# Kernel optimization log

Measured on AMD Instinct MI355X. Metric: run time of the kernel, lower is better.

## Reference

```python
"""Hybrid decoder trunk: DEPTH layers, each with a parallel-branch token mixer and a conv-gated MLP.

Each layer does the following.
  h   = RMSNorm_pre(x)
  One combined projection of h gives q/k/v for differential attention (A), q/k/v for three
  dilated sliding-window head groups (B), and two per-channel sigmoid gates.
  yA  = DiffAttn(h) @ W_A_out ; yB = DilatedMix(h) @ W_B_out
  x   = x + RMSNorm_post( (gA * yA + gB * yB) @ W_mix_out )
  x   = x + RMSNorm_post( ConvGLU(RMSNorm_pre(x)) )
Inputs: x (BATCH, SEQ, D_MODEL) float32; positions (BATCH, SEQ) int32; per-layer parameters stacked on
a leading DEPTH axis.
Output: (BATCH, SEQ, D_MODEL).
"""
import math
import jax, jax.numpy as jnp
from jax import lax
import numpy as np

D_MODEL = 1024
BATCH = 8
SEQ = 4096
DEPTH = 4

A_HEADS = 4
A_QK_DIM = 64
A_V_DIM = 2 * A_QK_DIM
A_WIDTH = A_HEADS * A_V_DIM
B_PAIRS = ((128, 1), (512, 4), (2048, 16))
B_GROUPS = len(B_PAIRS)
B_HEADS = 4
B_HEAD_DIM = 128
B_WIDTH = B_HEADS * B_HEAD_DIM
B_BLOCK = 128
Q_BLOCK = 128
A_Q_COLS = A_HEADS * 2 * A_QK_DIM
A_K_COLS = A_HEADS * 2 * A_QK_DIM
A_V_COLS = A_HEADS * A_V_DIM
B_COLS = B_GROUPS * B_WIDTH
GATE_COLS = 2 * D_MODEL
IN_COLS = A_Q_COLS + A_K_COLS + A_V_COLS + 3 * B_COLS + GATE_COLS
D_FF = 2816
CONV_WIDTH = 3
ROPE_THETA = 10000.0
NORM_EPS = 1e-6


def rms_norm(x, g):
    xf = x.astype(jnp.float32)
    y = xf * lax.rsqrt(jnp.mean(xf * xf, axis=-1, keepdims=True) + NORM_EPS)
    return (y * g.astype(jnp.float32)).astype(x.dtype)


def rope_tables(positions, dim):
    inv = ROPE_THETA ** (-jnp.arange(0, dim, 2, dtype=jnp.float32) / dim)
    ang = positions.astype(jnp.float32)[..., None] * inv
    return jnp.cos(ang)[:, :, None, None, :], jnp.sin(ang)[:, :, None, None, :]


def apply_rope(t, cos, sin):
    tf = t.astype(jnp.float32)
    t1, t2 = jnp.split(tf, 2, axis=-1)
    return jnp.concatenate([t1 * cos - t2 * sin, t2 * cos + t1 * sin], axis=-1).astype(t.dtype)


def diff_attention(q, k, v, lam):
    """q,k: (B,S,H,2,dqk); v: (B,S,H,dv). Causal, (softmax1 - lam*softmax2) @ v, swept in query blocks."""
    b, s, h, _, dqk = q.shape
    nq = s // Q_BLOCK
    scale = dqk ** -0.5
    qb = q.reshape(b, nq, Q_BLOCK, h, 2, dqk).transpose(1, 0, 2, 3, 4, 5)
    kpos = jnp.arange(s)

    def one_block(args):
        qi, i = args
        sc = jnp.einsum('bqhcd,bkhcd->bchqk', qi, k).astype(jnp.float32) * scale
        qpos = i * Q_BLOCK + jnp.arange(Q_BLOCK)
        causal = kpos[None, :] <= qpos[:, None]
        p = jax.nn.softmax(jnp.where(causal, sc, -jnp.inf), axis=-1)
        a = p[:, 0] - lam * p[:, 1]
        return jnp.einsum('bhqk,bkhd->bqhd', a.astype(v.dtype), v)

    o = lax.map(one_block, (qb, jnp.arange(nq)))
    return o.transpose(1, 0, 2, 3, 4).reshape(b, s, h, v.shape[-1])


def dilated_group(q, k, v, window, dil):
    """Causal dilated window attention: query t attends t, t-dil, ..., t-window.
    Keys are gathered by stride via residue classes mod dil; on each subsequence the pattern is a
    band of width window//dil, handled with (previous block, current block) key pairs.
    q,k,v: (B,S,H,D). Returns output (B,S,H,D) and log-sum-exp (B,S,H)."""
    b, s, h, d = q.shape
    L = s // dil
    nwin = window // dil
    nb = -(-L // B_BLOCK)
    Lp = nb * B_BLOCK

    def to_blocks(t):
        t = t.reshape(b, L, dil, h, d).transpose(0, 2, 1, 3, 4)
        t = jnp.pad(t, ((0, 0), (0, 0), (0, Lp - L), (0, 0), (0, 0)))
        return t.reshape(b, dil, nb, B_BLOCK, h, d)

    def with_prev(t):
        prev = jnp.pad(t[:, :, :-1], ((0, 0), (0, 0), (1, 0), (0, 0), (0, 0), (0, 0)))
        return jnp.concatenate([prev, t], axis=3)

    qb, kb, vb = to_blocks(q), to_blocks(k), to_blocks(v)
    kk, vv = with_prev(kb), with_prev(vb)
    sc = jnp.einsum('brnqhd,brnkhd->brnhqk', qb, kk).astype(jnp.float32) * (d ** -0.5)
    qi = jnp.arange(B_BLOCK)[:, None]
    kj = jnp.arange(2 * B_BLOCK)[None, :]
    rel = qi - kj + B_BLOCK
    kabs = jnp.arange(nb)[:, None, None] * B_BLOCK + kj - B_BLOCK
    valid = (rel >= 0) & (rel <= nwin) & (kabs >= 0)
    sc = jnp.where(valid[None, None, :, None], sc, -jnp.inf)
    m = jnp.max(sc, axis=-1, keepdims=True)
    p = jnp.exp(sc - m)
    den = jnp.sum(p, axis=-1, keepdims=True)
    o = jnp.einsum('brnhqk,brnkhd->brnqhd', (p / den).astype(v.dtype), vv)
    lse = (m + jnp.log(den))[..., 0].transpose(0, 1, 2, 4, 3)

    def from_blocks(t):
        t = t.reshape((b, dil, Lp) + t.shape[4:])[:, :, :L]
        t = jnp.moveaxis(t, 1, 2)
        return t.reshape((b, s) + t.shape[3:])

    return from_blocks(o), from_blocks(lse)


def causal_depthwise_conv(u, w, bias):
    """u: (B,S,C); w: (CONV_WIDTH,C), last tap = current position; bias: (C,)."""
    s = u.shape[1]
    up = jnp.pad(u, ((0, 0), (CONV_WIDTH - 1, 0), (0, 0)))
    out = sum(up[:, j:j + s] * w[j] for j in range(CONV_WIDTH))
    return out + bias


def setup_inputs(seed: int = 0) -> dict:
    key = jax.random.key(seed)
    ks = jax.random.split(key, 20)
    f32 = jnp.float32

    def nrm(k, shape, scale):
        return jax.random.normal(k, shape, f32) * scale

    def gain(k, shape):
        return 1.0 + 0.05 * jax.random.normal(k, shape, f32)

    x = jax.random.normal(ks[0], (BATCH, SEQ, D_MODEL), f32)
    offset = jax.random.randint(ks[1], (BATCH, 1), 0, 1024, dtype=jnp.int32)
    positions = (offset + jnp.arange(SEQ, dtype=jnp.int32)[None, :]).astype(jnp.int32)
    return {
        "x": x,
        "positions": positions,
        "pre_mix_g": gain(ks[2], (DEPTH, D_MODEL)),
        "w_in": nrm(ks[3], (DEPTH, D_MODEL, IN_COLS), D_MODEL ** -0.5),
        "diff_lambda": nrm(ks[4], (DEPTH, 4, A_QK_DIM), 0.1),
        "diff_head_g": gain(ks[5], (DEPTH, A_V_DIM)),
        "w_a_out": nrm(ks[6], (DEPTH, A_WIDTH, D_MODEL), A_WIDTH ** -0.5),
        "w_b_out": nrm(ks[7], (DEPTH, B_WIDTH, D_MODEL), B_WIDTH ** -0.5),
        "w_mix_out": nrm(ks[8], (DEPTH, D_MODEL, D_MODEL), D_MODEL ** -0.5),
        "post_mix_g": gain(ks[9], (DEPTH, D_MODEL)),
        "pre_ffn_g": gain(ks[10], (DEPTH, D_MODEL)),
        "w_up": nrm(ks[11], (DEPTH, D_MODEL, 2 * D_FF), D_MODEL ** -0.5),
        "conv_w": nrm(ks[12], (DEPTH, CONV_WIDTH, 2 * D_FF), CONV_WIDTH ** -0.5),
        "conv_b": nrm(ks[13], (DEPTH, 2 * D_FF), 0.01),
        "w_down": nrm(ks[14], (DEPTH, D_FF, D_MODEL), D_FF ** -0.5),
        "post_ffn_g": gain(ks[15], (DEPTH, D_MODEL)),
    }


def reference(x, positions, pre_mix_g, w_in, diff_lambda, diff_head_g, w_a_out, w_b_out,
              w_mix_out, post_mix_g, pre_ffn_g, w_up, conv_w, conv_b, w_down, post_ffn_g):
    b, s, _ = x.shape
    cos_a, sin_a = rope_tables(positions, A_QK_DIM)
    cos_b, sin_b = rope_tables(positions, B_HEAD_DIM)
    split_at = np.cumsum([A_Q_COLS, A_K_COLS, A_V_COLS, B_COLS, B_COLS, B_COLS]).tolist()

    for l in range(DEPTH):
        h = rms_norm(x, pre_mix_g[l])
        proj = h @ w_in[l]
        qa, ka, va, qb, kb, vb, gates = jnp.split(proj, split_at, axis=-1)

        qa = apply_rope(qa.reshape(b, s, A_HEADS, 2, A_QK_DIM), cos_a, sin_a)
        ka = apply_rope(ka.reshape(b, s, A_HEADS, 2, A_QK_DIM), cos_a, sin_a)
        va = va.reshape(b, s, A_HEADS, A_V_DIM)
        lam_init = 0.8 - 0.6 * math.exp(-0.3 * l)
        lv = diff_lambda[l].astype(jnp.float32)
        lam = jnp.exp(jnp.sum(lv[0] * lv[1])) - jnp.exp(jnp.sum(lv[2] * lv[3])) + lam_init
        oa = diff_attention(qa, ka, va, lam)
        oa = rms_norm(oa, diff_head_g[l]) * (1.0 - lam_init)
        ya = oa.reshape(b, s, A_WIDTH) @ w_a_out[l]

        qb = apply_rope(qb.reshape(b, s, B_GROUPS, B_HEADS, B_HEAD_DIM), cos_b, sin_b)
        kb = apply_rope(kb.reshape(b, s, B_GROUPS, B_HEADS, B_HEAD_DIM), cos_b, sin_b)
        vb = vb.reshape(b, s, B_GROUPS, B_HEADS, B_HEAD_DIM)
        outs, lses = [], []
        for g, (window, dil) in enumerate(B_PAIRS):
            o_g, lse_g = dilated_group(qb[:, :, g], kb[:, :, g], vb[:, :, g], window, dil)
            outs.append(o_g)
            lses.append(lse_g)
        wts = jax.nn.softmax(jnp.stack(lses, axis=0), axis=0)
        ob = jnp.einsum('gbsh,gbshd->bshd', wts.astype(x.dtype), jnp.stack(outs, axis=0))
        yb = ob.reshape(b, s, B_WIDTH) @ w_b_out[l]

        g_a, g_b = jnp.split(jax.nn.sigmoid(gates), 2, axis=-1)
        mix = (g_a * ya + g_b * yb) @ w_mix_out[l]
        x = x + rms_norm(mix, post_mix_g[l])

        h = rms_norm(x, pre_ffn_g[l])
        u = causal_depthwise_conv(h @ w_up[l], conv_w[l], conv_b[l])
        gate, val = jnp.split(u, 2, axis=-1)
        y = (jax.nn.gelu(gate, approximate=True) * val) @ w_down[l]
        x = x + rms_norm(y, post_ffn_g[l])
    return x
```

## Files before the change

kernel.hip:

```cpp
#include <hip/hip_runtime.h>
#include <hip/hip_cooperative_groups.h>
#include <cstdio>
#include <cstdint>
namespace cg = cooperative_groups;

#ifndef MK_SINGLE
#define MK_SINGLE 1
#endif

#ifndef MK_ONLY
#define MK_ONLY -1
#endif
#define PH_EN(k) ((MK_ONLY) < 0 || (MK_ONLY) == (k))
#define LAS __attribute__((address_space(3)))
typedef unsigned short bf16_t;
typedef short bf16x8 __attribute__((ext_vector_type(8)));
typedef short s16x4 __attribute__((ext_vector_type(4)));
typedef float f32x4 __attribute__((ext_vector_type(4)));
typedef float f32x2 __attribute__((ext_vector_type(2)));
typedef unsigned u32x4 __attribute__((ext_vector_type(4)));
typedef unsigned u32x2 __attribute__((ext_vector_type(2)));
typedef __bf16 bf2_t __attribute__((ext_vector_type(2)));

constexpr int DM = 1024, NBATCH = 8, SEQ = 4096, DEPTH = 4, NTOK = NBATCH * SEQ, INC = 8192, DFF = 2816, UPC = 2 * DFF;
constexpr float EPS = 1e-6f;
constexpr float LOG2E = 1.4426950408889634f;
constexpr int NPH = 11;
constexpr int LDS_MAIN = 131072;
constexpr int LDS_BYTES = LDS_MAIN + 16;

constexpr size_t W_IN = 0, W_A = W_IN + (size_t)INC * DM * 2, W_B = W_A + (size_t)DM * 512 * 2, W_MIX = W_B + (size_t)DM * 512 * 2,
                 W_UP = W_MIX + (size_t)DM * DM * 2, W_DOWN = W_UP + (size_t)UPC * DM * 2, W_END = W_DOWN + (size_t)DM * DFF * 2;
constexpr size_t WS_BAR = (W_END + 255) & ~(size_t)255;
constexpr size_t WS_BAR_BYTES = 16384;
constexpr size_t WS_HB = WS_BAR + WS_BAR_BYTES;
constexpr size_t WS_CH = WS_HB + (size_t)NTOK * DM * 2;
constexpr size_t PER_TOK = 16896 + 2048 + 5120 + 48;

struct Params {
    const float* x_in; const int* pos; const float* pre_mix_g; const float* w_in; const float* diff_lambda; const float* diff_head_g;
    const float* w_a_out; const float* w_b_out; const float* w_mix_out; const float* post_mix_g; const float* pre_ffn_g;
    const float* w_up; const float* conv_w; const float* conv_b; const float* w_down; const float* post_ffn_g;
    float* out; unsigned char* ws;
    int Mc, nchunk, ph_lo, ph_hi;
};

__device__ __forceinline__ unsigned pack2(float a, float b) { f32x2 v = {a, b}; bf2_t r = __builtin_convertvector(v, bf2_t); return __builtin_bit_cast(unsigned, r); }
__device__ __forceinline__ float bflo(unsigned u) { return __uint_as_float(u << 16); }
__device__ __forceinline__ float bfhi(unsigned u) { return __uint_as_float(u & 0xffff0000u); }
__device__ __forceinline__ int opaque_tid() { int t = threadIdx.x; asm volatile("" : "+v"(t)); return t; }
__device__ __forceinline__ int opaque_bid() { int t = blockIdx.x; asm volatile("" : "+s"(t)); return t; }
__device__ __forceinline__ float wave_sum(float v) {
#pragma unroll
    for (int o = 32; o > 0; o >>= 1) v += __shfl_xor(v, o);
    return v;
}

namespace pg8 {
constexpr int BM = 256, BK = 64, HALF = 128, HTB = HALF * BK * 2, STAGE_BYTES = 8 * HTB, NXCD = 8, WGM = 8;
__device__ __forceinline__ int lds_byte(int r, int c) { const int st = (r >> 4) * 2 + (c >> 5), rr = r & 15, cc = c & 31, ob = rr * 64 + cc * 2; return st * 1024 + (ob ^ (((ob >> 9) & 1) << 5)); }
__device__ __forceinline__ void stage_rc(int b, int& R, int& C) { const int st = b / 1024, sb = b % 1024, swz = sb ^ (((sb >> 9) & 1) << 5); R = (st >> 1) * 16 + swz / 64; C = (st & 1) * 32 + (swz % 64) / 2; }
__device__ __forceinline__ int perm32(int rho) { const int n = rho >> 4, i = rho & 15; return 8 * (i >> 2) + 4 * n + (i & 3); }

struct Unit { int pm, pn; };
struct Gemm { const bf16_t* A; const bf16_t* Bt; int M, N, K, lda; };

struct StaticOrder {
    int nM, nN, nwg, G, c;
    __device__ void init(int M, int N, int G_, int c_) { nM = M / BM; nN = N / BM; nwg = nM * nN; G = G_; c = c_; }
    __device__ bool next(int i, Unit& u) const {
        const long L = (long)i * G + c; if (L >= nwg) return false;
        int wgid = (int)L; { const int q = nwg / NXCD, r = nwg % NXCD, xcd = wgid % NXCD, off = wgid / NXCD; wgid = (xcd < r ? xcd * (q + 1) : r * (q + 1) + (xcd - r) * q) + off; }
        const int nig = WGM * nN, gid = wgid / nig, fm = gid * WGM, gsz = (nM - fm) < WGM ? (nM - fm) : WGM;
        u.pm = fm + ((wgid % nig) % gsz); u.pn = (wgid % nig) / gsz; return true;
    }
};

template <class Epi>
__device__ __forceinline__ void gemm_phase(LAS unsigned char* lds, const Gemm g, const StaticOrder& S, const Epi& E) {
    const int tid = opaque_tid(), wid = __builtin_amdgcn_readfirstlane(tid >> 6), lane = tid & 63, wr = wid >> 2, wc = wid & 3, fr = lane & 15, fq = lane >> 4;
    const int K = g.K, nt = K / BK, lda = g.lda;
    unsigned voffA[2], voffB[2];
#pragma unroll
    for (int i = 0; i < 2; ++i) { int R, C; stage_rc(tid * 16 + i * 8192, R, C); const int Rb = Epi::PERM ? ((R & ~31) + perm32(R & 31)) : R;
        voffA[i] = (unsigned)(R * lda + C) * 2u; voffB[i] = (unsigned)(Rb * K + C) * 2u; }
    const size_t kstep = (size_t)(BK * 2);
    const size_t hstepA = (size_t)HALF * lda * 2, hstepB = (size_t)HALF * K * 2;
    const size_t tstepA = 2 * hstepA, tstepB = 2 * hstepB;
    const unsigned ldsw = (unsigned)wid * 1024u;
    const int aoff = lds_byte(wr * 64 + fr, fq * 8), boff = lds_byte(wc * 32 + fr, fq * 8);
#define PG8_SA(b, h) (((b) * 2 + (h)) * HTB)
#define PG8_SB(b, h) ((4 + (b) * 2 + (h)) * HTB)
#define PG8_STAGE(bufoff, gbase, voff) do { _Pragma("unroll") for (int _i = 0; _i < 2; ++_i) \
        __builtin_amdgcn_global_load_lds((const unsigned*)((const char*)(gbase) + (voff)[_i]), (LAS unsigned*)(lds + (bufoff) + ldsw + _i * 8192), 16, 0, 0); } while (0)
#define PG8_LDA(dst, b, h) do { _Pragma("unroll") for (int m = 0; m < 4; ++m) _Pragma("unroll") for (int k = 0; k < 2; ++k) dst[m][k] = *(const LAS bf16x8*)(lds + PG8_SA(b, h) + aoff + m * 2048 + k * 1024); } while (0)
#define PG8_LDB(dst, b, h) do { _Pragma("unroll") for (int n = 0; n < 2; ++n) _Pragma("unroll") for (int k = 0; k < 2; ++k) dst[n][k] = *(const LAS bf16x8*)(lds + PG8_SB(b, h) + boff + n * 2048 + k * 1024); } while (0)
#define PG8_MMA(ai, bj, At, Bt) do { __builtin_amdgcn_s_setprio(1); _Pragma("unroll") for (int m = 0; m < 4; ++m) _Pragma("unroll") for (int n = 0; n < 2; ++n) _Pragma("unroll") for (int k = 0; k < 2; ++k) \
        acc[ai][bj][m][n] = __builtin_amdgcn_mfma_f32_16x16x32_bf16(Bt[n][k], At[m][k], acc[ai][bj][m][n], 0, 0, 0); __builtin_amdgcn_s_setprio(0); } while (0)
#define PG8_WAIT_V(n) asm volatile("s_waitcnt vmcnt(" #n ")" ::: "memory")
#define PG8_WAIT_L(n) asm volatile("s_waitcnt lgkmcnt(" #n ")" ::: "memory")
#define PG8_BAR __builtin_amdgcn_s_barrier()
#define PG8_SCHED __builtin_amdgcn_sched_barrier(0)
    Unit cur, nxt; int ui = 0;
    if (!S.next(0, cur)) return;
    f32x4 acc[2][2][4][2];
#pragma unroll
    for (int a = 0; a < 2; ++a)
#pragma unroll
        for (int b = 0; b < 2; ++b)
#pragma unroll
            for (int m = 0; m < 4; ++m)
#pragma unroll
                for (int n = 0; n < 2; ++n) acc[a][b][m][n] = (f32x4){0.f, 0.f, 0.f, 0.f};
    bf16x8 At[4][2], B0[2][2], B1[2][2];
    const char* cA = (const char*)g.A + (size_t)cur.pm * tstepA; const char* cB = (const char*)g.Bt + (size_t)cur.pn * tstepB;
    PG8_STAGE(PG8_SB(0, 0), cB, voffB); PG8_STAGE(PG8_SA(0, 0), cA, voffA); PG8_STAGE(PG8_SB(0, 1), cB + hstepB, voffB); PG8_STAGE(PG8_SA(0, 1), cA + hstepA, voffA);
    if (wr == 1) PG8_BAR;
    PG8_WAIT_V(4); PG8_BAR;
    PG8_STAGE(PG8_SB(1, 0), cB + kstep, voffB); PG8_STAGE(PG8_SA(1, 0), cA + kstep, voffA); PG8_STAGE(PG8_SB(1, 1), cB + hstepB + kstep, voffB);
    PG8_WAIT_V(6); PG8_BAR;
    for (;;) {
        const bool has_next = S.next(ui + 1, nxt);
        const char* nA = has_next ? (const char*)g.A + (size_t)nxt.pm * tstepA : cA; const char* nB = has_next ? (const char*)g.Bt + (size_t)nxt.pn * tstepB : cB;
        for (int t = 0; t < nt; t += 2) {
            const bool last = (t == nt - 2);
            const char* a1 = cA + (size_t)(t + 1) * kstep;
            const char* a2 = last ? nA : cA + (size_t)(t + 2) * kstep; const char* b2 = last ? nB : cB + (size_t)(t + 2) * kstep;
            const char* a3 = a2 + kstep; const char* b3 = b2 + kstep;
            PG8_LDB(B0, 0, 0); PG8_SCHED; PG8_LDA(At, 0, 0); PG8_STAGE(PG8_SA(1, 1), a1 + hstepA, voffA);
            PG8_WAIT_L(8); PG8_BAR; PG8_WAIT_L(0); PG8_MMA(0, 0, At, B0); PG8_BAR; PG8_SCHED;
            PG8_LDB(B1, 0, 1); PG8_STAGE(PG8_SB(0, 0), b2, voffB);
            PG8_BAR; PG8_WAIT_L(0); PG8_MMA(0, 1, At, B1); PG8_BAR;
            PG8_LDA(At, 0, 1); PG8_STAGE(PG8_SA(0, 0), a2, voffA);
            PG8_BAR; PG8_WAIT_L(0); PG8_MMA(1, 0, At, B0); PG8_BAR; PG8_SCHED;
            PG8_STAGE(PG8_SB(0, 1), b2 + hstepB, voffB);
            PG8_WAIT_V(6); PG8_BAR; PG8_MMA(1, 1, At, B1); PG8_BAR;
            PG8_LDB(B0, 1, 0); PG8_SCHED; PG8_LDA(At, 1, 0); PG8_STAGE(PG8_SA(0, 1), a2 + hstepA, voffA);
            PG8_WAIT_L(8); PG8_BAR; PG8_WAIT_L(0); PG8_MMA(0, 0, At, B0); PG8_BAR; PG8_SCHED;
            PG8_LDB(B1, 1, 1); PG8_STAGE(PG8_SB(1, 0), b3, voffB);
            PG8_BAR; PG8_WAIT_L(0); PG8_MMA(0, 1, At, B1); PG8_BAR;
            PG8_LDA(At, 1, 1); PG8_STAGE(PG8_SA(1, 0), a3, voffA);
            PG8_BAR; PG8_WAIT_L(0); PG8_MMA(1, 0, At, B0); PG8_BAR; PG8_SCHED;
            PG8_STAGE(PG8_SB(1, 1), b3 + hstepB, voffB);
            PG8_WAIT_V(6); PG8_BAR; PG8_MMA(1, 1, At, B1); PG8_BAR;
        }
        E(acc, cur, wr, wc, fr, fq);
        if (!has_next) break;
#pragma unroll
        for (int a = 0; a < 2; ++a)
#pragma unroll
            for (int b = 0; b < 2; ++b)
#pragma unroll
                for (int m = 0; m < 4; ++m)
#pragma unroll
                    for (int n = 0; n < 2; ++n) acc[a][b][m][n] = (f32x4){0.f, 0.f, 0.f, 0.f};
        cur = nxt; cA = nA; cB = nB; ++ui;
    }
    PG8_WAIT_V(0);
    if (wr == 0) PG8_BAR;
    PG8_BAR;
#undef PG8_SA
#undef PG8_SB
#undef PG8_STAGE
#undef PG8_LDA
#undef PG8_LDB
#undef PG8_MMA
#undef PG8_WAIT_V
#undef PG8_WAIT_L
#undef PG8_BAR
#undef PG8_SCHED
}

struct EpiProj {
    static constexpr bool PERM = true;
    bf16_t* O; const int* pos;
    __device__ __forceinline__ void operator()(const f32x4 (&acc)[2][2][4][2], const Unit& u, int wr, int wc, int fr, int fq) const {
        const int pn = u.pn;
        int type;
        if (pn < 4) type = 1; else if (pn < 6) type = 0; else if (pn < 18) type = 2; else if (pn < 24) type = 0; else type = 3;
        float inv[2][4];
#pragma unroll
        for (int bj = 0; bj < 2; ++bj)
#pragma unroll
            for (int i = 0; i < 4; ++i) inv[bj][i] = 0.f;
        if (type == 1 || type == 2) {
            const int dim = type == 1 ? 64 : 128;
            const float c1 = (type == 1 ? (2.f / 64.f) : (2.f / 128.f)) * 13.287712379549449f;
#pragma unroll
            for (int bj = 0; bj < 2; ++bj) {
                const int col = pn * 256 + bj * 128 + wc * 32 + 8 * fq; const int jf0 = (col & (dim - 1)) >> 1;
#pragma unroll
                for (int i = 0; i < 4; ++i) inv[bj][i] = __builtin_amdgcn_exp2f(-(float)(jf0 + i) * c1 - 2.651496129472319f);
            }
        }
#pragma unroll
        for (int ai = 0; ai < 2; ++ai)
#pragma unroll
            for (int m = 0; m < 4; ++m) {
                const int row = u.pm * 256 + ai * 128 + wr * 64 + m * 16 + fr;
                const float posf = (float)pos[row];
#pragma unroll
                for (int bj = 0; bj < 2; ++bj) {
                    const int col = pn * 256 + bj * 128 + wc * 32 + 8 * fq;
                    f32x4 v0 = acc[ai][bj][m][0], v1 = acc[ai][bj][m][1];
                    float v[8] = {v0[0], v0[1], v0[2], v0[3], v1[0], v1[1], v1[2], v1[3]};
                    if (type == 1 || type == 2) {
#pragma unroll
                        for (int i = 0; i < 4; ++i) {
                            float rev = posf * inv[bj][i]; rev -= __builtin_rintf(rev);
                            const float sn = __builtin_amdgcn_sinf(rev), cs = __builtin_amdgcn_cosf(rev);
                            const float x1 = v[2 * i], x2 = v[2 * i + 1];
                            v[2 * i] = x1 * cs - x2 * sn; v[2 * i + 1] = x2 * cs + x1 * sn;
                        }
                    } else if (type == 3) {
#pragma unroll
                        for (int i = 0; i < 8; ++i) v[i] = __builtin_amdgcn_rcpf(1.f + __builtin_amdgcn_exp2f(-v[i] * LOG2E));
                    }
                    u32x4 o = {pack2(v[0], v[1]), pack2(v[2], v[3]), pack2(v[4], v[5]), pack2(v[6], v[7])};
                    *(u32x4*)(O + (size_t)row * INC + col) = o;
                }
            }
    }
};
struct EpiBf16 {
    static constexpr bool PERM = true;
    bf16_t* O; int ldc;
    __device__ __forceinline__ void operator()(const f32x4 (&acc)[2][2][4][2], const Unit& u, int wr, int wc, int fr, int fq) const {
#pragma unroll
        for (int ai = 0; ai < 2; ++ai)
#pragma unroll
            for (int m = 0; m < 4; ++m) {
                const int row = u.pm * 256 + ai * 128 + wr * 64 + m * 16 + fr;
#pragma unroll
                for (int bj = 0; bj < 2; ++bj) {
                    const int col = u.pn * 256 + bj * 128 + wc * 32 + 8 * fq;
                    f32x4 v0 = acc[ai][bj][m][0], v1 = acc[ai][bj][m][1];
                    u32x4 o = {pack2(v0[0], v0[1]), pack2(v0[2], v0[3]), pack2(v1[0], v1[1]), pack2(v1[2], v1[3])};
                    *(u32x4*)(O + (size_t)row * ldc + col) = o;
                }
            }
    }
};
template <int MODE> struct EpiGate {
    static constexpr bool PERM = true;
    bf16_t* Z; const bf16_t* P; int goff;
    __device__ __forceinline__ void operator()(const f32x4 (&acc)[2][2][4][2], const Unit& u, int wr, int wc, int fr, int fq) const {
#pragma unroll
        for (int ai = 0; ai < 2; ++ai)
#pragma unroll
            for (int m = 0; m < 4; ++m) {
                const int row = u.pm * 256 + ai * 128 + wr * 64 + m * 16 + fr;
#pragma unroll
                for (int bj = 0; bj < 2; ++bj) {
                    const int col = u.pn * 256 + bj * 128 + wc * 32 + 8 * fq;
                    f32x4 v0 = acc[ai][bj][m][0], v1 = acc[ai][bj][m][1];
                    const u32x4 gt = *(const u32x4*)(P + (size_t)row * INC + goff + col);
                    float r[8] = {v0[0] * bflo(gt[0]), v0[1] * bfhi(gt[0]), v0[2] * bflo(gt[1]), v0[3] * bfhi(gt[1]),
                                  v1[0] * bflo(gt[2]), v1[1] * bfhi(gt[2]), v1[2] * bflo(gt[3]), v1[3] * bfhi(gt[3])};
                    u32x4* zp = (u32x4*)(Z + (size_t)row * DM + col);
                    if (MODE == 1) { const u32x4 zo = *zp;
                        r[0] += bflo(zo[0]); r[1] += bfhi(zo[0]); r[2] += bflo(zo[1]); r[3] += bfhi(zo[1]);
                        r[4] += bflo(zo[2]); r[5] += bfhi(zo[2]); r[6] += bflo(zo[3]); r[7] += bfhi(zo[3]); }
                    u32x4 o = {pack2(r[0], r[1]), pack2(r[2], r[3]), pack2(r[4], r[5]), pack2(r[6], r[7])};
                    *zp = o;
                }
            }
    }
};
struct EpiF32 {
    static constexpr bool PERM = false;
    float* C; int ldc;
    __device__ __forceinline__ void operator()(const f32x4 (&acc)[2][2][4][2], const Unit& u, int wr, int wc, int fr, int fq) const {
#pragma unroll
        for (int ai = 0; ai < 2; ++ai)
#pragma unroll
            for (int m = 0; m < 4; ++m) {
                float* rowp = C + (size_t)(u.pm * 256 + ai * 128 + wr * 64 + m * 16 + fr) * ldc + u.pn * 256 + wc * 32 + 4 * fq;
#pragma unroll
                for (int bj = 0; bj < 2; ++bj)
#pragma unroll
                    for (int n = 0; n < 2; ++n) *(f32x4*)(rowp + bj * 128 + n * 16) = acc[ai][bj][m][n];
            }
    }
};
}

__device__ __forceinline__ void convert_matrix(const float* __restrict__ src, bf16_t* __restrict__ dst, int K, int N, int kind, const float* __restrict__ rowg, float rowmul,
                                               int tile0, int ntiles_total_before, int& item, int stride, LAS float* tile) {
    const int nTk = K / 64, nT = (N / 64) * nTk;
    const int tid = opaque_tid();
    while (item < ntiles_total_before + nT) {
        const int t = item - ntiles_total_before; const int tn = t / nTk, tk = t % nTk;
        {
            const int nl = tid & 63, kl0 = tid >> 6; const int ns = tn * 64 + nl;
            int no = ns; float cs = 1.f;
            if (kind == 0) {
                if (ns < 1024) { const int pp = ns & 63; no = (ns & ~63) + (pp & 1) * 32 + (pp >> 1); if (ns < 512) cs = 0.125f * LOG2E; }
                else if (ns >= 1536 && ns < 4608) { const int pp = ns & 127; no = (ns & ~127) + (pp & 1) * 64 + (pp >> 1); if (ns < 3072) cs = 0.08838834764831845f * LOG2E; }
            } else if (kind == 4) { no = (ns & 1) ? DFF + (ns >> 1) : (ns >> 1); }
#pragma unroll
            for (int i = 0; i < 8; ++i) { const int kl = kl0 + 8 * i, k = tk * 64 + kl;
                float v = src[(size_t)k * N + no] * cs;
                if (rowg) v *= rowg[(kind == 1) ? (k & 127) : k] * rowmul;
                tile[kl * 65 + nl] = v; }
        }
        __syncthreads();
        {
            const int kl = tid & 63, nl0 = tid >> 6;
#pragma unroll
            for (int i = 0; i < 8; ++i) { const int nl = nl0 + 8 * i;
                const unsigned pk = pack2(tile[kl * 65 + nl], 0.f);
                dst[(size_t)(tn * 64 + nl) * K + tk * 64 + kl] = (bf16_t)(pk & 0xffffu); }
        }
        __syncthreads();
        item += stride;
    }
    (void)tile0;
}

__device__ void convert_weights(const Params& p, int l, LAS unsigned char* lds) {
    LAS float* tile = (LAS float*)lds;
    unsigned char* ws = p.ws;
    int item = opaque_bid(); const int stride = gridDim.x; int before = 0;
    const float lam_init = 0.8f - 0.6f * __expf(-0.3f * (float)l);
    convert_matrix(p.w_in + (size_t)l * DM * INC, (bf16_t*)(ws + W_IN), DM, INC, 0, p.pre_mix_g + l * DM, 1.f, 0, before, item, stride, tile); before += (INC / 64) * (DM / 64);
    convert_matrix(p.w_a_out + (size_t)l * 512 * DM, (bf16_t*)(ws + W_A), 512, DM, 1, p.diff_head_g + l * 128, 1.f - lam_init, 0, before, item, stride, tile); before += (DM / 64) * (512 / 64);
    convert_matrix(p.w_b_out + (size_t)l * 512 * DM, (bf16_t*)(ws + W_B), 512, DM, 2, nullptr, 1.f, 0, before, item, stride, tile); before += (DM / 64) * (512 / 64);
    convert_matrix(p.w_mix_out + (size_t)l * DM * DM, (bf16_t*)(ws + W_MIX), DM, DM, 2, nullptr, 1.f, 0, before, item, stride, tile); before += (DM / 64) * (DM / 64);
    convert_matrix(p.w_up + (size_t)l * DM * UPC, (bf16_t*)(ws + W_UP), DM, UPC, 4, p.pre_ffn_g + l * DM, 1.f, 0, before, item, stride, tile); before += (UPC / 64) * (DM / 64);
    convert_matrix(p.w_down + (size_t)l * DFF * DM, (bf16_t*)(ws + W_DOWN), DFF, DM, 2, nullptr, 1.f, 0, before, item, stride, tile);
}

__device__ void rowpass(const float* __restrict__ xsrc, const float* __restrict__ add, const float* __restrict__ g, float* __restrict__ xdst, bf16_t* __restrict__ hb, int rows) {
    const int tid = opaque_tid(); const int lane = tid & 63, wv = tid >> 6;
    for (int r = opaque_bid() * 8 + wv; r < rows; r += gridDim.x * 8) {
        f32x4 xv[4];
#pragma unroll
        for (int i = 0; i < 4; ++i) xv[i] = *(const f32x4*)(xsrc + (size_t)r * DM + i * 256 + lane * 4);
        if (add) {
            f32x4 av[4]; float ss = 0.f;
#pragma unroll
            for (int i = 0; i < 4; ++i) { av[i] = *(const f32x4*)(add + (size_t)r * DM + i * 256 + lane * 4); ss += av[i][0] * av[i][0] + av[i][1] * av[i][1] + av[i][2] * av[i][2] + av[i][3] * av[i][3]; }
            ss = wave_sum(ss);
            const float rs = __builtin_amdgcn_rsqf(ss * (1.f / DM) + EPS);
#pragma unroll
            for (int i = 0; i < 4; ++i) { const f32x4 gv = *(const f32x4*)(g + i * 256 + lane * 4);
                xv[i] = xv[i] + av[i] * gv * rs;
                *(f32x4*)(xdst + (size_t)r * DM + i * 256 + lane * 4) = xv[i]; }
        }
        if (hb) {
            float ss = 0.f;
#pragma unroll
            for (int i = 0; i < 4; ++i) ss += xv[i][0] * xv[i][0] + xv[i][1] * xv[i][1] + xv[i][2] * xv[i][2] + xv[i][3] * xv[i][3];
            ss = wave_sum(ss);
            const float rs = __builtin_amdgcn_rsqf(ss * (1.f / DM) + EPS);
#pragma unroll
            for (int i = 0; i < 4; ++i) { u32x2 o = {pack2(xv[i][0] * rs, xv[i][1] * rs), pack2(xv[i][2] * rs, xv[i][3] * rs)};
                *(u32x2*)(hb + (size_t)r * DM + i * 256 + lane * 4) = o; }
        }
    }
}

struct AttnJob {
    const bf16_t* Q; const bf16_t* K; const bf16_t* V;
    int t0, dil, n, jt0, jt1, W;
    bf16_t* O; int ldo; float* lse; float lam;
};
constexpr int KSTR = 272, VSTR = 288, KBYTES = 64 * KSTR, VBYTES = 64 * VSTR, ABUF = KBYTES + VBYTES;

template <int NC>
__device__ __forceinline__ void attn_job(const AttnJob& J, LAS unsigned char* lds) {
    const int tid = opaque_tid(), lane = tid & 63, w = __builtin_amdgcn_readfirstlane(tid >> 6), li = lane & 15, g = lane >> 4;
    const int qidx = J.n * 128 + w * 16 + li;
    const size_t qtok = (size_t)J.t0 + (size_t)J.dil * qidx;
    bf16x8 qf[4];
    { const bf16_t* qp = J.Q + qtok * INC + 8 * g;
#pragma unroll
      for (int f = 0; f < 4; ++f) qf[f] = *(const bf16x8*)(qp + f * 32); }
    f32x4 oacc[NC][8];
#pragma unroll
    for (int c = 0; c < NC; ++c)
#pragma unroll
        for (int d = 0; d < 8; ++d) oacc[c][d] = (f32x4){0.f, 0.f, 0.f, 0.f};
    float mrun[NC], lrun[NC];
#pragma unroll
    for (int c = 0; c < NC; ++c) { mrun[c] = -INFINITY; lrun[c] = 0.f; }

    const int srow = tid >> 4, sch = tid & 15;
    u32x4 kst[2], vst[2];
    auto gload = [&](int j) {
#pragma unroll
        for (int i = 0; i < 2; ++i) { const size_t tok = (size_t)J.t0 + (size_t)J.dil * (64 * j + srow + 32 * i);
            kst[i] = *(const u32x4*)(J.K + tok * INC + sch * 8); vst[i] = *(const u32x4*)(J.V + tok * INC + sch * 8); }
    };
    auto lstore = [&](int b) {
#pragma unroll
        for (int i = 0; i < 2; ++i) { *(LAS u32x4*)(lds + b * ABUF + (srow + 32 * i) * KSTR + sch * 16) = kst[i];
            *(LAS u32x4*)(lds + b * ABUF + KBYTES + (srow + 32 * i) * VSTR + sch * 16) = vst[i]; }
    };
    gload(J.jt0); lstore(0);
    __syncthreads();
    const int qlo = J.n * 128 + w * 16, qhi = qlo + 15;
    for (int j = J.jt0; j < J.jt1; ++j) {
        const int cb = (j - J.jt0) & 1;
        const bool more = (j + 1 < J.jt1);
        if (more) gload(j + 1);
        const int relmax = qhi - 64 * j, relmin = qlo - (64 * j + 63);
        if (relmax >= 0 && relmin <= J.W) {
            const bool needmask = (relmin < 0) || (relmax > J.W);
            LAS unsigned char* kb_ = lds + cb * ABUF; LAS unsigned char* vb_ = kb_ + KBYTES;
            f32x4 sacc[NC][4];
#pragma unroll
            for (int c = 0; c < NC; ++c)
#pragma unroll
                for (int kb = 0; kb < 4; ++kb) sacc[c][kb] = (f32x4){0.f, 0.f, 0.f, 0.f};
#pragma unroll
            for (int kb = 0; kb < 4; ++kb)
#pragma unroll
                for (int f = 0; f < 4; ++f) {
                    const bf16x8 kf = *(const LAS bf16x8*)(kb_ + (kb * 16 + li) * KSTR + (f * 32 + 8 * g) * 2);
                    const int c = (NC == 2) ? (f >> 1) : 0;
                    sacc[c][kb] = __builtin_amdgcn_mfma_f32_16x16x32_bf16(kf, qf[f], sacc[c][kb], 0, 0, 0);
                }
            bf16x8 pf[NC][2];
#pragma unroll
            for (int c = 0; c < NC; ++c) {
                if (needmask) {
#pragma unroll
                    for (int kb = 0; kb < 4; ++kb)
#pragma unroll
                        for (int r = 0; r < 4; ++r) { const int rel = qidx - (64 * j + 16 * kb + 4 * g + r);
                            if (rel < 0 || rel > J.W) sacc[c][kb][r] = -INFINITY; }
                }
                float tm = -INFINITY;
#pragma unroll
                for (int kb = 0; kb < 4; ++kb)
#pragma unroll
                    for (int r = 0; r < 4; ++r) tm = fmaxf(tm, sacc[c][kb][r]);
                tm = fmaxf(tm, __shfl_xor(tm, 16)); tm = fmaxf(tm, __shfl_xor(tm, 32));
                const float mnew = fmaxf(mrun[c], tm);
                const float muse = (mnew == -INFINITY) ? 0.f : mnew;
                const float alpha = __builtin_amdgcn_exp2f(mrun[c] - muse);
                mrun[c] = mnew;
                float ps = 0.f;
                float pv[4][4];
#pragma unroll
                for (int kb = 0; kb < 4; ++kb)
#pragma unroll
                    for (int r = 0; r < 4; ++r) { pv[kb][r] = __builtin_amdgcn_exp2f(sacc[c][kb][r] - muse); ps += pv[kb][r]; }
                lrun[c] = lrun[c] * alpha + ps;
#pragma unroll
                for (int d = 0; d < 8; ++d) oacc[c][d] = oacc[c][d] * alpha;
#pragma unroll
                for (int kk = 0; kk < 2; ++kk) {
                    u32x4 pk = {pack2(pv[2 * kk][0], pv[2 * kk][1]), pack2(pv[2 * kk][2], pv[2 * kk][3]),
                                pack2(pv[2 * kk + 1][0], pv[2 * kk + 1][1]), pack2(pv[2 * kk + 1][2], pv[2 * kk + 1][3])};
                    pf[c][kk] = __builtin_bit_cast(bf16x8, pk);
                }
            }
#pragma unroll
            for (int kk = 0; kk < 2; ++kk)
#pragma unroll
                for (int d = 0; d < 8; ++d) {
                    LAS unsigned char* vp = vb_ + (kk * 32 + 4 * g + (li >> 2)) * VSTR + (li & 3) * 8 + d * 32;
                    const s16x4 lo = __builtin_amdgcn_ds_read_tr16_b64_v4i16((LAS s16x4*)vp);
                    const s16x4 hi = __builtin_amdgcn_ds_read_tr16_b64_v4i16((LAS s16x4*)(vp + 16 * VSTR));
                    const bf16x8 vf = {lo[0], lo[1], lo[2], lo[3], hi[0], hi[1], hi[2], hi[3]};
#pragma unroll
                    for (int c = 0; c < NC; ++c) oacc[c][d] = __builtin_amdgcn_mfma_f32_16x16x32_bf16(vf, pf[c][kk], oacc[c][d], 0, 0, 0);
                }
        }
        if (more) lstore(cb ^ 1);
        __syncthreads();
    }
    float linv[NC];
#pragma unroll
    for (int c = 0; c < NC; ++c) { float l = lrun[c]; l += __shfl_xor(l, 16); l += __shfl_xor(l, 32); lrun[c] = l; linv[c] = 1.f / l; }
    bf16_t* op = J.O + qtok * J.ldo + 4 * g;
    if (NC == 2) {
        float ss = 0.f;
#pragma unroll
        for (int d = 0; d < 8; ++d)
#pragma unroll
            for (int r = 0; r < 4; ++r) { const float v = oacc[0][d][r] * linv[0] - J.lam * oacc[NC - 1][d][r] * linv[NC - 1]; oacc[0][d][r] = v; ss += v * v; }
        ss += __shfl_xor(ss, 16); ss += __shfl_xor(ss, 32);
        const float rs = __builtin_amdgcn_rsqf(ss * (1.f / 128.f) + EPS);
#pragma unroll
        for (int d = 0; d < 8; ++d) { u32x2 o = {pack2(oacc[0][d][0] * rs, oacc[0][d][1] * rs), pack2(oacc[0][d][2] * rs, oacc[0][d][3] * rs)};
            *(u32x2*)(op + 16 * d) = o; }
    } else {
#pragma unroll
        for (int d = 0; d < 8; ++d) { u32x2 o = {pack2(oacc[0][d][0] * linv[0], oacc[0][d][1] * linv[0]), pack2(oacc[0][d][2] * linv[0], oacc[0][d][3] * linv[0])};
            *(u32x2*)(op + 16 * d) = o; }
        if (g == 0) J.lse[qtok * 4] = mrun[0] + __builtin_amdgcn_logf(lrun[0]);
    }
}

__device__ void attn_phase(const Params& p, int l, const bf16_t* proj, bf16_t* oab, bf16_t* og, float* lse, LAS unsigned char* lds) {
    const int nbl = p.Mc / SEQ;
    const int nA = nbl * 4 * 16, nB = nbl * 384;
    float lam;
    { const int lane = opaque_tid() & 63; const float* lv = p.diff_lambda + l * 256;
      const float s1 = wave_sum(lv[lane] * lv[64 + lane]), s2 = wave_sum(lv[128 + lane] * lv[192 + lane]);
      lam = __expf(s1) - __expf(s2) + (0.8f - 0.6f * __expf(-0.3f * (float)l)); }
    for (int it = opaque_bid(); it < nA + nB; it += gridDim.x) {
        if (it < nA) {
            const int bh = it >> 4, pi = it & 15, bl = bh >> 2, h = bh & 3;
            const bf16_t* base = proj + (size_t)bl * SEQ * INC;
            for (int pass = 0; pass < 2; ++pass) {
                AttnJob J; J.Q = base + h * 128; J.K = base + 512 + h * 128; J.V = base + 1024 + h * 128;
                J.t0 = 0; J.dil = 1; J.n = pass == 0 ? 31 - pi : pi; J.jt0 = 0; J.jt1 = 2 * J.n + 2; J.W = 1 << 30;
                J.O = oab + (size_t)bl * SEQ * DM + h * 128; J.ldo = DM; J.lse = nullptr; J.lam = lam;
                attn_job<2>(J, lds);
            }
        } else {
            const int id = it - nA; const int bl = id / 384, rem = id % 384, gi = rem >> 7, h = (rem & 127) >> 5, idx = rem & 31;
            const int dil = 1 << (2 * gi), r = idx & (dil - 1), nblk = idx >> (2 * gi);
            const bf16_t* base = proj + (size_t)bl * SEQ * INC;
            AttnJob J; J.Q = base + 1536 + gi * 512 + h * 128; J.K = base + 3072 + gi * 512 + h * 128; J.V = base + 4608 + gi * 512 + h * 128;
            J.t0 = r; J.dil = dil; J.n = nblk; J.jt0 = nblk == 0 ? 0 : 2 * nblk - 2; J.jt1 = 2 * nblk + 2; J.W = 128;
            J.O = og + ((size_t)gi * p.Mc + (size_t)bl * SEQ) * 512 + h * 128; J.ldo = 512; J.lse = lse + ((size_t)gi * p.Mc + (size_t)bl * SEQ) * 4 + h; J.lam = 0.f;
            attn_job<1>(J, lds);
        }
    }
}

__device__ void combine_phase(const Params& p, const bf16_t* og, const float* lse, bf16_t* oab) {
    const int tid = opaque_tid(); const int lane = tid & 63, wv = tid >> 6, h = lane >> 4;
    const size_t Mc = p.Mc;
    for (int r = opaque_bid() * 8 + wv; r < p.Mc; r += gridDim.x * 8) {
        const float l0 = lse[(size_t)r * 4 + h], l1 = lse[(Mc + r) * 4 + h], l2 = lse[(2 * Mc + r) * 4 + h];
        const float mx = fmaxf(l0, fmaxf(l1, l2));
        float w0 = __builtin_amdgcn_exp2f(l0 - mx), w1 = __builtin_amdgcn_exp2f(l1 - mx), w2 = __builtin_amdgcn_exp2f(l2 - mx);
        const float inv = 1.f / (w0 + w1 + w2); w0 *= inv; w1 *= inv; w2 *= inv;
        const u32x4 a = *(const u32x4*)(og + (size_t)r * 512 + lane * 8), b = *(const u32x4*)(og + (Mc + r) * 512 + lane * 8), c = *(const u32x4*)(og + (2 * Mc + r) * 512 + lane * 8);
        u32x4 o;
#pragma unroll
        for (int i = 0; i < 4; ++i) o[i] = pack2(w0 * bflo(a[i]) + w1 * bflo(b[i]) + w2 * bflo(c[i]), w0 * bfhi(a[i]) + w1 * bfhi(b[i]) + w2 * bfhi(c[i]));
        *(u32x4*)(oab + (size_t)r * DM + 512 + lane * 8) = o;
    }
}

__device__ __forceinline__ float gelu_tanh(float x) {
    const float t = 0.7978845608028654f * (x + 0.044715f * x * x * x);
    return x * __builtin_amdgcn_rcpf(1.f + __builtin_amdgcn_exp2f(-2.f * LOG2E * t));
}
__device__ void convglu_phase(const Params& p, int l, const bf16_t* u, bf16_t* a) {
    const int ncg = DFF / 4; const int nitems = (p.Mc / 16) * ncg;
    const float* cw = p.conv_w + (size_t)l * 3 * UPC; const float* cb = p.conv_b + (size_t)l * UPC;
    for (int item = opaque_bid() * 512 + opaque_tid(); item < nitems; item += gridDim.x * 512) {
        const int cg_ = item % ncg, tg = item / ncg; const int j0 = cg_ * 4, t0 = tg * 16;
        f32x4 wg[3], wv[3];
#pragma unroll
        for (int t = 0; t < 3; ++t) { wg[t] = *(const f32x4*)(cw + t * UPC + j0); wv[t] = *(const f32x4*)(cw + t * UPC + DFF + j0); }
        const f32x4 bg = *(const f32x4*)(cb + j0), bv = *(const f32x4*)(cb + DFF + j0);
        f32x4 g2 = {0.f, 0.f, 0.f, 0.f}, v2 = g2, g1 = g2, v1 = g2;
        if ((t0 & (SEQ - 1)) != 0) {
            const u32x4 r2 = *(const u32x4*)(u + (size_t)(t0 - 2) * UPC + 2 * j0), r1 = *(const u32x4*)(u + (size_t)(t0 - 1) * UPC + 2 * j0);
#pragma unroll
            for (int k = 0; k < 4; ++k) { g2[k] = bflo(r2[k]); v2[k] = bfhi(r2[k]); g1[k] = bflo(r1[k]); v1[k] = bfhi(r1[k]); }
        }
#pragma unroll 4
        for (int i = 0; i < 16; ++i) {
            const u32x4 rc = *(const u32x4*)(u + (size_t)(t0 + i) * UPC + 2 * j0);
            f32x4 g0, v0;
#pragma unroll
            for (int k = 0; k < 4; ++k) { g0[k] = bflo(rc[k]); v0[k] = bfhi(rc[k]); }
            const f32x4 cgv = wg[0] * g2 + wg[1] * g1 + wg[2] * g0 + bg;
            const f32x4 cvv = wv[0] * v2 + wv[1] * v1 + wv[2] * v0 + bv;
            u32x2 o = {pack2(gelu_tanh(cgv[0]) * cvv[0], gelu_tanh(cgv[1]) * cvv[1]), pack2(gelu_tanh(cgv[2]) * cvv[2], gelu_tanh(cgv[3]) * cvv[3])};
            *(u32x2*)(a + (size_t)(t0 + i) * DFF + j0) = o;
            g2 = g1; v2 = v1; g1 = g0; v1 = v0;
        }
    }
}

#define XB_TMO      128
#define XB_XCNT(j)  (256  + 64 * (j))
#define XB_XSUB(j)  (1280 + 64 * (j))
#define XB_XGEN(j)  (2304 + 64 * (j))
#define XB_TOP      3328
#define XB_TOPGEN   3392
#define XCD_BAR_WORDS 3456
#define XB_SPIN_CAP (1u << 22)
__device__ __forceinline__ unsigned xb_ld(unsigned* p)              { return __hip_atomic_load(p, __ATOMIC_RELAXED, __HIP_MEMORY_SCOPE_AGENT); }
__device__ __forceinline__ unsigned xb_add(unsigned* p, unsigned v) { return __hip_atomic_fetch_add(p, v, __ATOMIC_RELAXED, __HIP_MEMORY_SCOPE_AGENT); }
__device__ __forceinline__ unsigned xb_xcc_id() { return (unsigned)__builtin_amdgcn_s_getreg((3 << 11) | 20) & 0xFu; }
#define XB_SPIN(cond, bar) do { unsigned _sp = 0; while (cond) { __builtin_amdgcn_s_sleep(1); \
    if ((++_sp & 255u) == 0u) { if (xb_ld(&(bar)[XB_TMO])) break; if (_sp > XB_SPIN_CAP) { atomicAdd(&(bar)[XB_TMO], 1u); break; } } } } while (0)
struct XcdBarrier { unsigned* bar; unsigned x; volatile LAS unsigned* st; };
__device__ __forceinline__ XcdBarrier xcd_barrier_post(unsigned* bar, volatile LAS unsigned* st) {
    XcdBarrier b; b.bar = bar; b.x = xb_xcc_id(); b.st = st;
    if (threadIdx.x == 0) (void)xb_add(&bar[XB_XCNT(b.x)], 1u);
    return b;
}
__device__ __forceinline__ void xcd_barrier_complete(unsigned* bar, unsigned x, unsigned& nloc, unsigned& nx) {
    const unsigned G = gridDim.x * gridDim.y * gridDim.z;
    unsigned sum, cnt, mine, sp = 0u;
    for (;;) {
        sum = 0u; cnt = 0u; mine = 0u;
#pragma unroll
        for (unsigned j = 0; j < 16; ++j) { const unsigned c = xb_ld(&bar[XB_XCNT(j)]); sum += c; cnt += (c > 0u) ? 1u : 0u; mine = (j == x) ? c : mine; }
        if (sum == G) break;
        __builtin_amdgcn_s_sleep(1);
        if ((++sp & 255u) == 0u) { if (xb_ld(&bar[XB_TMO])) break; if (sp > XB_SPIN_CAP) { atomicAdd(&bar[XB_TMO], 1u); break; } }
    }
    nloc = mine > 0u ? mine : 1u; nx = cnt > 0u ? cnt : 1u;
}
__device__ __forceinline__ void xcd_barrier(const XcdBarrier& b) {
    asm volatile("s_waitcnt vmcnt(0)" ::: "memory");
    __syncthreads();
    if (threadIdx.x == 0) {
        unsigned* bar = b.bar;
        __builtin_amdgcn_s_waitcnt(0);
        unsigned nloc = b.st[0], nx = b.st[1];
        if (nloc == 0u) { xcd_barrier_complete(bar, b.x, nloc, nx); b.st[0] = nloc; b.st[1] = nx; }
        const unsigned old = xb_add(&bar[XB_XSUB(b.x)], 1u);
        const unsigned gen = old / nloc;
        if (old + 1u == (gen + 1u) * nloc) {
            __builtin_amdgcn_fence(__ATOMIC_RELEASE, "agent");
            asm volatile("s_waitcnt vmcnt(0)" ::: "memory");
            const unsigned og = xb_add(&bar[XB_TOP], 1u);
            const unsigned tg = og / nx;
            if (og + 1u == (tg + 1u) * nx) xb_add(&bar[XB_TOPGEN], 1u);
            else XB_SPIN(xb_ld(&bar[XB_TOPGEN]) == tg, bar);
            __builtin_amdgcn_fence(__ATOMIC_ACQUIRE, "agent");
            xb_add(&bar[XB_XGEN(b.x)], 1u);
            asm volatile("s_waitcnt vmcnt(0)" ::: "memory");
        } else {
            XB_SPIN(xb_ld(&bar[XB_XGEN(b.x)]) == gen, bar);
            __builtin_amdgcn_fence(__ATOMIC_ACQUIRE, "agent");
            asm volatile("s_waitcnt vmcnt(0)" ::: "memory");
        }
    }
    __syncthreads();
}

__device__ __forceinline__ void run_step(const Params& p, int step, LAS unsigned char* lds) {
    unsigned char* ws = p.ws;
    bf16_t* HB = (bf16_t*)(ws + WS_HB);
    const size_t Mc = p.Mc;
    unsigned char* R1 = ws + WS_CH; unsigned char* R2 = R1 + Mc * 16896; unsigned char* R3 = R2 + Mc * 2048; float* LSE = (float*)(R3 + Mc * 5120);
    bf16_t* proj = (bf16_t*)R1; bf16_t* ubuf = (bf16_t*)R1; bf16_t* abuf = (bf16_t*)(R1 + Mc * 11264);
    bf16_t* zbuf = (bf16_t*)R2; bf16_t* hb2 = (bf16_t*)R2;
    bf16_t* oab = (bf16_t*)R3; bf16_t* og = (bf16_t*)(R3 + Mc * 2048); float* mix = (float*)R3;
    if (step == 0) {
        if (!PH_EN(100)) return;
        rowpass(p.x_in, nullptr, nullptr, nullptr, HB, NTOK);
        convert_weights(p, 0, lds);
        return;
    }
    const int s1 = step - 1; const int ph = s1 % NPH; const int lc = s1 / NPH; const int c = lc % p.nchunk, l = lc / p.nchunk;
    const size_t row0 = (size_t)c * Mc;
    pg8::StaticOrder S;
    switch (ph) {
    case 0: if (PH_EN(0)) { pg8::Gemm g{HB + row0 * DM, (const bf16_t*)(ws + W_IN), (int)Mc, INC, DM, DM}; S.init((int)Mc, INC, gridDim.x, opaque_bid());
              pg8::EpiProj E{proj, p.pos + row0}; pg8::gemm_phase(lds, g, S, E); } break;
    case 1: if (PH_EN(1)) attn_phase(p, l, proj, oab, og, LSE, lds); break;
    case 2: if (PH_EN(2)) combine_phase(p, og, LSE, oab); break;
    case 3: if (PH_EN(3)) { pg8::Gemm g{oab, (const bf16_t*)(ws + W_A), (int)Mc, DM, 512, DM}; S.init((int)Mc, DM, gridDim.x, opaque_bid());
              pg8::EpiGate<0> E{zbuf, proj, 6144}; pg8::gemm_phase(lds, g, S, E); } break;
    case 4: if (PH_EN(4)) { pg8::Gemm g{oab + 512, (const bf16_t*)(ws + W_B), (int)Mc, DM, 512, DM}; S.init((int)Mc, DM, gridDim.x, opaque_bid());
              pg8::EpiGate<1> E{zbuf, proj, 7168}; pg8::gemm_phase(lds, g, S, E); } break;
    case 5: if (PH_EN(5)) { pg8::Gemm g{zbuf, (const bf16_t*)(ws + W_MIX), (int)Mc, DM, DM, DM}; S.init((int)Mc, DM, gridDim.x, opaque_bid());
              pg8::EpiF32 E{mix, DM}; pg8::gemm_phase(lds, g, S, E); } break;
    case 6: if (PH_EN(6)) rowpass((l == 0 ? p.x_in : p.out) + row0 * DM, mix, p.post_mix_g + l * DM, p.out + row0 * DM, hb2, (int)Mc); break;
    case 7: if (PH_EN(7)) { pg8::Gemm g{hb2, (const bf16_t*)(ws + W_UP), (int)Mc, UPC, DM, DM}; S.init((int)Mc, UPC, gridDim.x, opaque_bid());
              pg8::EpiBf16 E{ubuf, UPC}; pg8::gemm_phase(lds, g, S, E); } break;
    case 8: if (PH_EN(8)) convglu_phase(p, l, ubuf, abuf); break;
    case 9: if (PH_EN(9)) { pg8::Gemm g{abuf, (const bf16_t*)(ws + W_DOWN), (int)Mc, DM, DFF, DFF}; S.init((int)Mc, DM, gridDim.x, opaque_bid());
              pg8::EpiF32 E{mix, DM}; pg8::gemm_phase(lds, g, S, E); } break;
    case 10: if (PH_EN(10)) { rowpass(p.out + row0 * DM, mix, p.post_ffn_g + l * DM, p.out + row0 * DM, (l + 1 < DEPTH) ? HB + row0 * DM : nullptr, (int)Mc);
             if (c == p.nchunk - 1 && l + 1 < DEPTH) convert_weights(p, l + 1, lds); }
             break;
    }
}

template <bool COOP>
__global__ void __launch_bounds__(512, 2) mk_fwd(Params p) {
    extern __shared__ __attribute__((aligned(16))) unsigned char smem[];
    LAS unsigned char* lds = (LAS unsigned char*)smem;
    XcdBarrier bar;
    if (COOP) {
        volatile LAS unsigned* st = (volatile LAS unsigned*)(lds + LDS_MAIN);
        if (threadIdx.x == 0) { st[0] = 0u; st[1] = 0u; }
        __syncthreads();
        bar = xcd_barrier_post((unsigned*)(p.ws + WS_BAR), st);
    }
    for (int step = p.ph_lo; step < p.ph_hi; ++step) {
        run_step(p, step, lds);
        if (COOP && step + 1 < p.ph_hi) {
            if (step == p.ph_lo) cg::this_grid().sync();
            else xcd_barrier(bar);
        }
    }
}

extern "C" void kernel_launch(void* const* d_in, const int* in_sizes, int n_in, void* d_out, int out_size, void* d_ws, size_t ws_size, hipStream_t stream) {
    static int grid = 0; static int Mc = 0;
    if (grid == 0) {
        int dev = 0, cus = 0, per_cu = 0;
        hipGetDevice(&dev);
        hipDeviceGetAttribute(&cus, hipDeviceAttributeMultiprocessorCount, dev);
        hipFuncSetAttribute((const void*)mk_fwd<true>, hipFuncAttributeMaxDynamicSharedMemorySize, LDS_BYTES);
        hipFuncSetAttribute((const void*)mk_fwd<false>, hipFuncAttributeMaxDynamicSharedMemorySize, LDS_BYTES);
        hipOccupancyMaxActiveBlocksPerMultiprocessor(&per_cu, (const void*)mk_fwd<true>, 512, LDS_BYTES);
        if (per_cu < 1) per_cu = 1;
        grid = cus * per_cu;
        Mc = NTOK;
        while (Mc > SEQ && WS_CH + (size_t)Mc * PER_TOK > ws_size) Mc >>= 1;
        fprintf(stderr, "kernel_launch: cus %d per_cu %d grid %d Mc %d ws %zu\n", cus, per_cu, grid, Mc, ws_size);
    }
    Params p{};
    p.x_in = (const float*)d_in[0]; p.pos = (const int*)d_in[1]; p.pre_mix_g = (const float*)d_in[2]; p.w_in = (const float*)d_in[3];
    p.diff_lambda = (const float*)d_in[4]; p.diff_head_g = (const float*)d_in[5]; p.w_a_out = (const float*)d_in[6]; p.w_b_out = (const float*)d_in[7];
    p.w_mix_out = (const float*)d_in[8]; p.post_mix_g = (const float*)d_in[9]; p.pre_ffn_g = (const float*)d_in[10]; p.w_up = (const float*)d_in[11];
    p.conv_w = (const float*)d_in[12]; p.conv_b = (const float*)d_in[13]; p.w_down = (const float*)d_in[14]; p.post_ffn_g = (const float*)d_in[15];
    p.out = (float*)d_out; p.ws = (unsigned char*)d_ws; p.Mc = Mc; p.nchunk = NTOK / Mc;
    const int nsteps = 1 + DEPTH * p.nchunk * NPH;
#if MK_SINGLE
    p.ph_lo = 0; p.ph_hi = nsteps;
    if (hipMemsetAsync((char*)d_ws + WS_BAR, 0, WS_BAR_BYTES, stream) != hipSuccess) fprintf(stderr, "memset of barrier words failed\n");
    void* args[] = {&p};
    hipError_t e = hipLaunchCooperativeKernel((const void*)mk_fwd<true>, dim3(grid), dim3(512), args, LDS_BYTES, stream);
    if (e != hipSuccess) fprintf(stderr, "cooperative launch failed: %s (grid %d)\n", hipGetErrorString(e), grid);
#else
    for (int s = 0; s < nsteps; ++s) {
        p.ph_lo = s; p.ph_hi = s + 1;
        hipLaunchKernelGGL(mk_fwd<false>, dim3(grid), dim3(512), LDS_BYTES, stream, p);
    }
#endif
    (void)in_sizes; (void)n_in; (void)out_size;
}
```

Measured before the change: 9.734 ms.

## Fuse conv-GLU into up-proj epilogue, use bf16 mix buffers, restructure attention softmax

Moves the causal depthwise conv and GELU gating into the up-projection GEMM epilogue, using a row permutation and DPP shifts so each lane holds adjacent tokens. A small fix-up phase recomputes the tile-edge tokens from saved edge rows, which removes the separate conv pass and the full up-projection buffer round trip. Also pads the projection row stride, stores the mix/down outputs as bf16 instead of fp32, and merges the combine step into the A-output GEMM phase. Attention now sweeps key tiles in reverse and uses a lazy-rescale softmax whose row sum is accumulated by MFMA. It adds an MK_REP repeat-timing hook and changes precision of the residual branch input.

```diff
diff --git a/kernel.hip b/kernel.hip
--- a/kernel.hip
+++ b/kernel.hip
@@ -8,6 +8,9 @@
 #define MK_SINGLE 1
 #endif
 
+#ifndef MK_REP
+#define MK_REP -1
+#endif
 #ifndef MK_ONLY
 #define MK_ONLY -1
 #endif
@@ -23,9 +26,10 @@
 typedef __bf16 bf2_t __attribute__((ext_vector_type(2)));
 
 constexpr int DM = 1024, NBATCH = 8, SEQ = 4096, DEPTH = 4, NTOK = NBATCH * SEQ, INC = 8192, DFF = 2816, UPC = 2 * DFF;
+constexpr int PLD = INC + 64;
 constexpr float EPS = 1e-6f;
 constexpr float LOG2E = 1.4426950408889634f;
-constexpr int NPH = 11;
+constexpr int NPH = 10;
 constexpr int LDS_MAIN = 131072;
 constexpr int LDS_BYTES = LDS_MAIN + 16;
 
@@ -83,7 +87,8 @@
     unsigned voffA[2], voffB[2];
 #pragma unroll
     for (int i = 0; i < 2; ++i) { int R, C; stage_rc(tid * 16 + i * 8192, R, C); const int Rb = Epi::PERM ? ((R & ~31) + perm32(R & 31)) : R;
-        voffA[i] = (unsigned)(R * lda + C) * 2u; voffB[i] = (unsigned)(Rb * K + C) * 2u; }
+        const int Ra = Epi::ROWPERM ? ((R & ~63) + 4 * (R & 15) + ((R >> 4) & 3)) : R;
+        voffA[i] = (unsigned)(Ra * lda + C) * 2u; voffB[i] = (unsigned)(Rb * K + C) * 2u; }
     const size_t kstep = (size_t)(BK * 2);
     const size_t hstepA = (size_t)HALF * lda * 2, hstepB = (size_t)HALF * K * 2;
     const size_t tstepA = 2 * hstepA, tstepB = 2 * hstepB;
@@ -172,7 +177,7 @@
 }
 
 struct EpiProj {
-    static constexpr bool PERM = true;
+    static constexpr bool PERM = true, ROWPERM = false;
     bf16_t* O; const int* pos;
     __device__ __forceinline__ void operator()(const f32x4 (&acc)[2][2][4][2], const Unit& u, int wr, int wc, int fr, int fq) const {
         const int pn = u.pn;
@@ -217,13 +222,13 @@
                         for (int i = 0; i < 8; ++i) v[i] = __builtin_amdgcn_rcpf(1.f + __builtin_amdgcn_exp2f(-v[i] * LOG2E));
                     }
                     u32x4 o = {pack2(v[0], v[1]), pack2(v[2], v[3]), pack2(v[4], v[5]), pack2(v[6], v[7])};
-                    *(u32x4*)(O + (size_t)row * INC + col) = o;
+                    *(u32x4*)(O + (size_t)row * PLD + col) = o;
                 }
             }
     }
 };
 struct EpiBf16 {
-    static constexpr bool PERM = true;
+    static constexpr bool PERM = true, ROWPERM = false;
     bf16_t* O; int ldc;
     __device__ __forceinline__ void operator()(const f32x4 (&acc)[2][2][4][2], const Unit& u, int wr, int wc, int fr, int fq) const {
 #pragma unroll
@@ -242,7 +247,7 @@
     }
 };
 template <int MODE> struct EpiGate {
-    static constexpr bool PERM = true;
+    static constexpr bool PERM = true, ROWPERM = false;
     bf16_t* Z; const bf16_t* P; int goff;
     __device__ __forceinline__ void operator()(const f32x4 (&acc)[2][2][4][2], const Unit& u, int wr, int wc, int fr, int fq) const {
 #pragma unroll
@@ -254,7 +259,7 @@
                 for (int bj = 0; bj < 2; ++bj) {
                     const int col = u.pn * 256 + bj * 128 + wc * 32 + 8 * fq;
                     f32x4 v0 = acc[ai][bj][m][0], v1 = acc[ai][bj][m][1];
-                    const u32x4 gt = *(const u32x4*)(P + (size_t)row * INC + goff + col);
+                    const u32x4 gt = *(const u32x4*)(P + (size_t)row * PLD + goff + col);
                     float r[8] = {v0[0] * bflo(gt[0]), v0[1] * bfhi(gt[0]), v0[2] * bflo(gt[1]), v0[3] * bfhi(gt[1]),
                                   v1[0] * bflo(gt[2]), v1[1] * bfhi(gt[2]), v1[2] * bflo(gt[3]), v1[3] * bfhi(gt[3])};
                     u32x4* zp = (u32x4*)(Z + (size_t)row * DM + col);
@@ -268,7 +273,7 @@
     }
 };
 struct EpiF32 {
-    static constexpr bool PERM = false;
+    static constexpr bool PERM = false, ROWPERM = false;
     float* C; int ldc;
     __device__ __forceinline__ void operator()(const f32x4 (&acc)[2][2][4][2], const Unit& u, int wr, int wc, int fr, int fq) const {
 #pragma unroll
@@ -281,6 +286,56 @@
 #pragma unroll
                     for (int n = 0; n < 2; ++n) *(f32x4*)(rowp + bj * 128 + n * 16) = acc[ai][bj][m][n];
             }
+    }
+};
+
+__device__ __forceinline__ float gelu_tanh_e(float x) {
+    const float t = 0.7978845608028654f * (x + 0.044715f * x * x * x);
+    return x * __builtin_amdgcn_rcpf(1.f + __builtin_amdgcn_exp2f(-2.f * LOG2E * t));
+}
+__device__ __forceinline__ float dpp_shr1(float v) { return __builtin_bit_cast(float, __builtin_amdgcn_update_dpp(0, __builtin_bit_cast(int, v), 0x111, 0xf, 0xf, true)); }
+struct EpiConvGlu {
+    static constexpr bool PERM = true, ROWPERM = true;
+    bf16_t* Aout; bf16_t* edge; const float* cw; const float* cb;
+    __device__ __forceinline__ void operator()(const f32x4 (&acc)[2][2][4][2], const Unit& u, int wr, int wc, int fr, int fq) const {
+#pragma unroll
+        for (int bj = 0; bj < 2; ++bj) {
+            const int col = u.pn * 256 + bj * 128 + wc * 32 + 8 * fq;
+            const int ch = col >> 1;
+            f32x4 wg[3], wv[3];
+#pragma unroll
+            for (int t = 0; t < 3; ++t) { wg[t] = *(const f32x4*)(cw + t * UPC + ch); wv[t] = *(const f32x4*)(cw + t * UPC + DFF + ch); }
+            const f32x4 bg = *(const f32x4*)(cb + ch), bv = *(const f32x4*)(cb + DFF + ch);
+#pragma unroll
+            for (int ai = 0; ai < 2; ++ai) {
+                const int tok0 = u.pm * 256 + ai * 128 + wr * 64;
+                f32x4 G[4], V[4];
+#pragma unroll
+                for (int m = 0; m < 4; ++m) { const f32x4 a0 = acc[ai][bj][m][0], a1 = acc[ai][bj][m][1];
+                    G[m] = (f32x4){a0[0], a0[2], a1[0], a1[2]}; V[m] = (f32x4){a0[1], a0[3], a1[1], a1[3]}; }
+                f32x4 Gp3, Gp2, Vp3, Vp2;
+#pragma unroll
+                for (int k = 0; k < 4; ++k) { Gp3[k] = dpp_shr1(G[3][k]); Gp2[k] = dpp_shr1(G[2][k]); Vp3[k] = dpp_shr1(V[3][k]); Vp2[k] = dpp_shr1(V[2][k]); }
+                bf16_t* eb = edge + (size_t)(tok0 >> 6) * 4 * UPC + col;
+                if (fr == 0) {
+#pragma unroll
+                    for (int m = 0; m < 2; ++m) { u32x4 o = {pack2(G[m][0], V[m][0]), pack2(G[m][1], V[m][1]), pack2(G[m][2], V[m][2]), pack2(G[m][3], V[m][3])}; *(u32x4*)(eb + (size_t)m * UPC) = o; }
+                }
+                if (fr == 15) {
+#pragma unroll
+                    for (int m = 2; m < 4; ++m) { u32x4 o = {pack2(G[m][0], V[m][0]), pack2(G[m][1], V[m][1]), pack2(G[m][2], V[m][2]), pack2(G[m][3], V[m][3])}; *(u32x4*)(eb + (size_t)m * UPC) = o; }
+                }
+#pragma unroll
+                for (int m = 0; m < 4; ++m) {
+                    const f32x4 g1 = (m >= 1) ? G[m >= 1 ? m - 1 : 0] : Gp3, g2 = (m >= 2) ? G[m >= 2 ? m - 2 : 0] : (m == 1 ? Gp3 : Gp2);
+                    const f32x4 v1 = (m >= 1) ? V[m >= 1 ? m - 1 : 0] : Vp3, v2 = (m >= 2) ? V[m >= 2 ? m - 2 : 0] : (m == 1 ? Vp3 : Vp2);
+                    const f32x4 cg_ = wg[0] * g2 + wg[1] * g1 + wg[2] * G[m] + bg;
+                    const f32x4 cv_ = wv[0] * v2 + wv[1] * v1 + wv[2] * V[m] + bv;
+                    u32x2 o = {pack2(gelu_tanh_e(cg_[0]) * cv_[0], gelu_tanh_e(cg_[1]) * cv_[1]), pack2(gelu_tanh_e(cg_[2]) * cv_[2], gelu_tanh_e(cg_[3]) * cv_[3])};
+                    *(u32x2*)(Aout + (size_t)(tok0 + 4 * fr + m) * DFF + ch) = o;
+                }
+            }
+        }
     }
 };
 }
@@ -331,33 +386,50 @@
     convert_matrix(p.w_down + (size_t)l * DFF * DM, (bf16_t*)(ws + W_DOWN), DFF, DM, 2, nullptr, 1.f, 0, before, item, stride, tile);
 }
 
-__device__ void rowpass(const float* __restrict__ xsrc, const float* __restrict__ add, const float* __restrict__ g, float* __restrict__ xdst, bf16_t* __restrict__ hb, int rows) {
+__device__ void rowpass(const float* __restrict__ xsrc, const bf16_t* __restrict__ add, const float* __restrict__ g, float* __restrict__ xdst, bf16_t* __restrict__ hb, int rows) {
     const int tid = opaque_tid(); const int lane = tid & 63, wv = tid >> 6;
-    for (int r = opaque_bid() * 8 + wv; r < rows; r += gridDim.x * 8) {
-        f32x4 xv[4];
-#pragma unroll
-        for (int i = 0; i < 4; ++i) xv[i] = *(const f32x4*)(xsrc + (size_t)r * DM + i * 256 + lane * 4);
-        if (add) {
-            f32x4 av[4]; float ss = 0.f;
-#pragma unroll
-            for (int i = 0; i < 4; ++i) { av[i] = *(const f32x4*)(add + (size_t)r * DM + i * 256 + lane * 4); ss += av[i][0] * av[i][0] + av[i][1] * av[i][1] + av[i][2] * av[i][2] + av[i][3] * av[i][3]; }
-            ss = wave_sum(ss);
-            const float rs = __builtin_amdgcn_rsqf(ss * (1.f / DM) + EPS);
-#pragma unroll
-            for (int i = 0; i < 4; ++i) { const f32x4 gv = *(const f32x4*)(g + i * 256 + lane * 4);
-                xv[i] = xv[i] + av[i] * gv * rs;
-                *(f32x4*)(xdst + (size_t)r * DM + i * 256 + lane * 4) = xv[i]; }
-        }
-        if (hb) {
-            float ss = 0.f;
-#pragma unroll
-            for (int i = 0; i < 4; ++i) ss += xv[i][0] * xv[i][0] + xv[i][1] * xv[i][1] + xv[i][2] * xv[i][2] + xv[i][3] * xv[i][3];
-            ss = wave_sum(ss);
-            const float rs = __builtin_amdgcn_rsqf(ss * (1.f / DM) + EPS);
-#pragma unroll
-            for (int i = 0; i < 4; ++i) { u32x2 o = {pack2(xv[i][0] * rs, xv[i][1] * rs), pack2(xv[i][2] * rs, xv[i][3] * rs)};
-                *(u32x2*)(hb + (size_t)r * DM + i * 256 + lane * 4) = o; }
-        }
+    constexpr int NR = 2;
+    const int rstride = gridDim.x * 8;
+    for (int r0 = opaque_bid() * 8 + wv; r0 < rows; r0 += rstride * NR) {
+        f32x4 xv[NR][4]; u32x2 avr[NR][4];
+#pragma unroll
+        for (int q = 0; q < NR; ++q) { const int r = r0 + q * rstride;
+            if (r < rows) {
+#pragma unroll
+                for (int i = 0; i < 4; ++i) xv[q][i] = *(const f32x4*)(xsrc + (size_t)r * DM + i * 256 + lane * 4);
+                if (add) {
+#pragma unroll
+                    for (int i = 0; i < 4; ++i) avr[q][i] = *(const u32x2*)(add + (size_t)r * DM + i * 256 + lane * 4);
+                }
+            } }
+#pragma unroll
+        for (int q = 0; q < NR; ++q) { const int r = r0 + q * rstride;
+            if (r < rows) {
+                if (add) {
+                    f32x4 av[1][4];
+#pragma unroll
+                    for (int i = 0; i < 4; ++i) av[0][i] = (f32x4){bflo(avr[q][i][0]), bfhi(avr[q][i][0]), bflo(avr[q][i][1]), bfhi(avr[q][i][1])};
+                    float ss = 0.f;
+#pragma unroll
+                    for (int i = 0; i < 4; ++i) ss += av[0][i][0] * av[0][i][0] + av[0][i][1] * av[0][i][1] + av[0][i][2] * av[0][i][2] + av[0][i][3] * av[0][i][3];
+                    ss = wave_sum(ss);
+                    const float rs = __builtin_amdgcn_rsqf(ss * (1.f / DM) + EPS);
+#pragma unroll
+                    for (int i = 0; i < 4; ++i) { const f32x4 gv = *(const f32x4*)(g + i * 256 + lane * 4);
+                        xv[q][i] = xv[q][i] + av[0][i] * gv * rs;
+                        *(f32x4*)(xdst + (size_t)r * DM + i * 256 + lane * 4) = xv[q][i]; }
+                }
+                if (hb) {
+                    float ss = 0.f;
+#pragma unroll
+                    for (int i = 0; i < 4; ++i) ss += xv[q][i][0] * xv[q][i][0] + xv[q][i][1] * xv[q][i][1] + xv[q][i][2] * xv[q][i][2] + xv[q][i][3] * xv[q][i][3];
+                    ss = wave_sum(ss);
+                    const float rs = __builtin_amdgcn_rsqf(ss * (1.f / DM) + EPS);
+#pragma unroll
+                    for (int i = 0; i < 4; ++i) { u32x2 o = {pack2(xv[q][i][0] * rs, xv[q][i][1] * rs), pack2(xv[q][i][2] * rs, xv[q][i][3] * rs)};
+                        *(u32x2*)(hb + (size_t)r * DM + i * 256 + lane * 4) = o; }
+                }
+            } }
     }
 }
 
@@ -374,37 +446,41 @@
     const int qidx = J.n * 128 + w * 16 + li;
     const size_t qtok = (size_t)J.t0 + (size_t)J.dil * qidx;
     bf16x8 qf[4];
-    { const bf16_t* qp = J.Q + qtok * INC + 8 * g;
+    { const bf16_t* qp = J.Q + qtok * PLD + 8 * g;
 #pragma unroll
       for (int f = 0; f < 4; ++f) qf[f] = *(const bf16x8*)(qp + f * 32); }
-    f32x4 oacc[NC][8];
-#pragma unroll
-    for (int c = 0; c < NC; ++c)
-#pragma unroll
-        for (int d = 0; d < 8; ++d) oacc[c][d] = (f32x4){0.f, 0.f, 0.f, 0.f};
-    float mrun[NC], lrun[NC];
-#pragma unroll
-    for (int c = 0; c < NC; ++c) { mrun[c] = -INFINITY; lrun[c] = 0.f; }
+    f32x4 oacc[NC][8], lacc[NC];
+#pragma unroll
+    for (int c = 0; c < NC; ++c) { lacc[c] = (f32x4){0.f, 0.f, 0.f, 0.f};
+#pragma unroll
+        for (int d = 0; d < 8; ++d) oacc[c][d] = (f32x4){0.f, 0.f, 0.f, 0.f}; }
+    float mref[NC];
+#pragma unroll
+    for (int c = 0; c < NC; ++c) mref[c] = 0.f;
+    bool first = true;
+    const bf16x8 ones = {16256, 16256, 16256, 16256, 16256, 16256, 16256, 16256};
 
     const int srow = tid >> 4, sch = tid & 15;
     u32x4 kst[2], vst[2];
     auto gload = [&](int j) {
 #pragma unroll
         for (int i = 0; i < 2; ++i) { const size_t tok = (size_t)J.t0 + (size_t)J.dil * (64 * j + srow + 32 * i);
-            kst[i] = *(const u32x4*)(J.K + tok * INC + sch * 8); vst[i] = *(const u32x4*)(J.V + tok * INC + sch * 8); }
+            kst[i] = *(const u32x4*)(J.K + tok * PLD + sch * 8); vst[i] = *(const u32x4*)(J.V + tok * PLD + sch * 8); }
     };
     auto lstore = [&](int b) {
 #pragma unroll
         for (int i = 0; i < 2; ++i) { *(LAS u32x4*)(lds + b * ABUF + (srow + 32 * i) * KSTR + sch * 16) = kst[i];
             *(LAS u32x4*)(lds + b * ABUF + KBYTES + (srow + 32 * i) * VSTR + sch * 16) = vst[i]; }
     };
-    gload(J.jt0); lstore(0);
+    const int ntile = J.jt1 - J.jt0;
+    gload(J.jt1 - 1); lstore(0);
     __syncthreads();
     const int qlo = J.n * 128 + w * 16, qhi = qlo + 15;
-    for (int j = J.jt0; j < J.jt1; ++j) {
-        const int cb = (j - J.jt0) & 1;
-        const bool more = (j + 1 < J.jt1);
-        if (more) gload(j + 1);
+    for (int jj = 0; jj < ntile; ++jj) {
+        const int j = J.jt1 - 1 - jj;
+        const int cb = jj & 1;
+        const bool more = (jj + 1 < ntile);
+        if (more) gload(j - 1);
         const int relmax = qhi - 64 * j, relmin = qlo - (64 * j + 63);
         if (relmax >= 0 && relmin <= J.W) {
             const bool needmask = (relmin < 0) || (relmax > J.W);
@@ -413,7 +489,7 @@
 #pragma unroll
             for (int c = 0; c < NC; ++c)
 #pragma unroll
-                for (int kb = 0; kb < 4; ++kb) sacc[c][kb] = (f32x4){0.f, 0.f, 0.f, 0.f};
+                for (int kb = 0; kb < 4; ++kb) sacc[c][kb] = (f32x4){-mref[c], -mref[c], -mref[c], -mref[c]};
 #pragma unroll
             for (int kb = 0; kb < 4; ++kb)
 #pragma unroll
@@ -422,35 +498,39 @@
                     const int c = (NC == 2) ? (f >> 1) : 0;
                     sacc[c][kb] = __builtin_amdgcn_mfma_f32_16x16x32_bf16(kf, qf[f], sacc[c][kb], 0, 0, 0);
                 }
+            if (needmask) {
+                asm volatile("" ::: "memory");
+#pragma unroll
+                for (int kb = 0; kb < 4; ++kb)
+#pragma unroll
+                    for (int r = 0; r < 4; ++r) { const int rel = qidx - (64 * j + 16 * kb + 4 * g + r);
+                        if (rel < 0 || rel > J.W) {
+#pragma unroll
+                            for (int c = 0; c < NC; ++c) sacc[c][kb][r] = -INFINITY; } }
+            }
             bf16x8 pf[NC][2];
 #pragma unroll
             for (int c = 0; c < NC; ++c) {
-                if (needmask) {
-#pragma unroll
-                    for (int kb = 0; kb < 4; ++kb)
-#pragma unroll
-                        for (int r = 0; r < 4; ++r) { const int rel = qidx - (64 * j + 16 * kb + 4 * g + r);
-                            if (rel < 0 || rel > J.W) sacc[c][kb][r] = -INFINITY; }
-                }
-                float tm = -INFINITY;
+                float tm = fmaxf(fmaxf(sacc[c][0][0], sacc[c][0][1]), fmaxf(sacc[c][0][2], sacc[c][0][3]));
+#pragma unroll
+                for (int kb = 1; kb < 4; ++kb) tm = fmaxf(fmaxf(tm, sacc[c][kb][0]), fmaxf(fmaxf(sacc[c][kb][1], sacc[c][kb][2]), sacc[c][kb][3]));
+                if (first || __any(tm > 8.f)) {
+                    asm volatile("" ::: "memory");
+                    tm = fmaxf(tm, __shfl_xor(tm, 16)); tm = fmaxf(tm, __shfl_xor(tm, 32));
+                    const float delta = first ? tm : fmaxf(tm, 0.f);
+                    const float alpha = first ? 1.f : __builtin_amdgcn_exp2f(-delta);
+                    mref[c] += delta;
+#pragma unroll
+                    for (int kb = 0; kb < 4; ++kb) sacc[c][kb] = sacc[c][kb] - delta;
+#pragma unroll
+                    for (int d = 0; d < 8; ++d) oacc[c][d] = oacc[c][d] * alpha;
+                    lacc[c] = lacc[c] * alpha;
+                }
+                float pv[4][4];
 #pragma unroll
                 for (int kb = 0; kb < 4; ++kb)
 #pragma unroll
-                    for (int r = 0; r < 4; ++r) tm = fmaxf(tm, sacc[c][kb][r]);
-                tm = fmaxf(tm, __shfl_xor(tm, 16)); tm = fmaxf(tm, __shfl_xor(tm, 32));
-                const float mnew = fmaxf(mrun[c], tm);
-                const float muse = (mnew == -INFINITY) ? 0.f : mnew;
-                const float alpha = __builtin_amdgcn_exp2f(mrun[c] - muse);
-                mrun[c] = mnew;
-                float ps = 0.f;
-                float pv[4][4];
-#pragma unroll
-                for (int kb = 0; kb < 4; ++kb)
-#pragma unroll
-                    for (int r = 0; r < 4; ++r) { pv[kb][r] = __builtin_amdgcn_exp2f(sacc[c][kb][r] - muse); ps += pv[kb][r]; }
-                lrun[c] = lrun[c] * alpha + ps;
-#pragma unroll
-                for (int d = 0; d < 8; ++d) oacc[c][d] = oacc[c][d] * alpha;
+                    for (int r = 0; r < 4; ++r) pv[kb][r] = __builtin_amdgcn_exp2f(sacc[c][kb][r]);
 #pragma unroll
                 for (int kk = 0; kk < 2; ++kk) {
                     u32x4 pk = {pack2(pv[2 * kk][0], pv[2 * kk][1]), pack2(pv[2 * kk][2], pv[2 * kk][3]),
@@ -458,8 +538,11 @@
                     pf[c][kk] = __builtin_bit_cast(bf16x8, pk);
                 }
             }
-#pragma unroll
-            for (int kk = 0; kk < 2; ++kk)
+            first = false;
+#pragma unroll
+            for (int kk = 0; kk < 2; ++kk) {
+#pragma unroll
+                for (int c = 0; c < NC; ++c) lacc[c] = __builtin_amdgcn_mfma_f32_16x16x32_bf16(ones, pf[c][kk], lacc[c], 0, 0, 0);
 #pragma unroll
                 for (int d = 0; d < 8; ++d) {
                     LAS unsigned char* vp = vb_ + (kk * 32 + 4 * g + (li >> 2)) * VSTR + (li & 3) * 8 + d * 32;
@@ -469,13 +552,14 @@
 #pragma unroll
                     for (int c = 0; c < NC; ++c) oacc[c][d] = __builtin_amdgcn_mfma_f32_16x16x32_bf16(vf, pf[c][kk], oacc[c][d], 0, 0, 0);
                 }
+            }
         }
         if (more) lstore(cb ^ 1);
         __syncthreads();
     }
-    float linv[NC];
-#pragma unroll
-    for (int c = 0; c < NC; ++c) { float l = lrun[c]; l += __shfl_xor(l, 16); l += __shfl_xor(l, 32); lrun[c] = l; linv[c] = 1.f / l; }
+    float linv[NC], lsum[NC];
+#pragma unroll
+    for (int c = 0; c < NC; ++c) { lsum[c] = lacc[c][0]; linv[c] = 1.f / lsum[c]; }
     bf16_t* op = J.O + qtok * J.ldo + 4 * g;
     if (NC == 2) {
         float ss = 0.f;
@@ -492,7 +576,7 @@
 #pragma unroll
         for (int d = 0; d < 8; ++d) { u32x2 o = {pack2(oacc[0][d][0] * linv[0], oacc[0][d][1] * linv[0]), pack2(oacc[0][d][2] * linv[0], oacc[0][d][3] * linv[0])};
             *(u32x2*)(op + 16 * d) = o; }
-        if (g == 0) J.lse[qtok * 4] = mrun[0] + __builtin_amdgcn_logf(lrun[0]);
+        if (g == 0) J.lse[qtok * 4] = mref[0] + __builtin_amdgcn_logf(lsum[0]);
     }
 }
 
@@ -506,7 +590,7 @@
     for (int it = opaque_bid(); it < nA + nB; it += gridDim.x) {
         if (it < nA) {
             const int bh = it >> 4, pi = it & 15, bl = bh >> 2, h = bh & 3;
-            const bf16_t* base = proj + (size_t)bl * SEQ * INC;
+            const bf16_t* base = proj + (size_t)bl * SEQ * PLD;
             for (int pass = 0; pass < 2; ++pass) {
                 AttnJob J; J.Q = base + h * 128; J.K = base + 512 + h * 128; J.V = base + 1024 + h * 128;
                 J.t0 = 0; J.dil = 1; J.n = pass == 0 ? 31 - pi : pi; J.jt0 = 0; J.jt1 = 2 * J.n + 2; J.W = 1 << 30;
@@ -516,7 +600,7 @@
         } else {
             const int id = it - nA; const int bl = id / 384, rem = id % 384, gi = rem >> 7, h = (rem & 127) >> 5, idx = rem & 31;
             const int dil = 1 << (2 * gi), r = idx & (dil - 1), nblk = idx >> (2 * gi);
-            const bf16_t* base = proj + (size_t)bl * SEQ * INC;
+            const bf16_t* base = proj + (size_t)bl * SEQ * PLD;
             AttnJob J; J.Q = base + 1536 + gi * 512 + h * 128; J.K = base + 3072 + gi * 512 + h * 128; J.V = base + 4608 + gi * 512 + h * 128;
             J.t0 = r; J.dil = dil; J.n = nblk; J.jt0 = nblk == 0 ? 0 : 2 * nblk - 2; J.jt1 = 2 * nblk + 2; J.W = 128;
             J.O = og + ((size_t)gi * p.Mc + (size_t)bl * SEQ) * 512 + h * 128; J.ldo = 512; J.lse = lse + ((size_t)gi * p.Mc + (size_t)bl * SEQ) * 4 + h; J.lam = 0.f;
@@ -545,32 +629,31 @@
     const float t = 0.7978845608028654f * (x + 0.044715f * x * x * x);
     return x * __builtin_amdgcn_rcpf(1.f + __builtin_amdgcn_exp2f(-2.f * LOG2E * t));
 }
-__device__ void convglu_phase(const Params& p, int l, const bf16_t* u, bf16_t* a) {
-    const int ncg = DFF / 4; const int nitems = (p.Mc / 16) * ncg;
+__device__ void convfix_phase(const Params& p, int l, const bf16_t* edge, bf16_t* a) {
+    const int ncg = DFF / 4; const int nitems = (p.Mc / 64) * ncg;
     const float* cw = p.conv_w + (size_t)l * 3 * UPC; const float* cb = p.conv_b + (size_t)l * UPC;
     for (int item = opaque_bid() * 512 + opaque_tid(); item < nitems; item += gridDim.x * 512) {
-        const int cg_ = item % ncg, tg = item / ncg; const int j0 = cg_ * 4, t0 = tg * 16;
+        const int cg_ = item % ncg, k = item / ncg; const int j0 = cg_ * 4;
         f32x4 wg[3], wv[3];
 #pragma unroll
         for (int t = 0; t < 3; ++t) { wg[t] = *(const f32x4*)(cw + t * UPC + j0); wv[t] = *(const f32x4*)(cw + t * UPC + DFF + j0); }
         const f32x4 bg = *(const f32x4*)(cb + j0), bv = *(const f32x4*)(cb + DFF + j0);
-        f32x4 g2 = {0.f, 0.f, 0.f, 0.f}, v2 = g2, g1 = g2, v1 = g2;
-        if ((t0 & (SEQ - 1)) != 0) {
-            const u32x4 r2 = *(const u32x4*)(u + (size_t)(t0 - 2) * UPC + 2 * j0), r1 = *(const u32x4*)(u + (size_t)(t0 - 1) * UPC + 2 * j0);
-#pragma unroll
-            for (int k = 0; k < 4; ++k) { g2[k] = bflo(r2[k]); v2[k] = bfhi(r2[k]); g1[k] = bflo(r1[k]); v1[k] = bfhi(r1[k]); }
-        }
-#pragma unroll 4
-        for (int i = 0; i < 16; ++i) {
-            const u32x4 rc = *(const u32x4*)(u + (size_t)(t0 + i) * UPC + 2 * j0);
-            f32x4 g0, v0;
-#pragma unroll
-            for (int k = 0; k < 4; ++k) { g0[k] = bflo(rc[k]); v0[k] = bfhi(rc[k]); }
-            const f32x4 cgv = wg[0] * g2 + wg[1] * g1 + wg[2] * g0 + bg;
-            const f32x4 cvv = wv[0] * v2 + wv[1] * v1 + wv[2] * v0 + bv;
+        f32x4 g[4], v[4];
+        const bool has_prev = ((k * 64) & (SEQ - 1)) != 0;
+#pragma unroll
+        for (int r = 0; r < 4; ++r) {
+            u32x4 raw = {0u, 0u, 0u, 0u};
+            if (r >= 2) raw = *(const u32x4*)(edge + ((size_t)k * 4 + (r - 2)) * UPC + 2 * j0);
+            else if (has_prev) raw = *(const u32x4*)(edge + ((size_t)(k - 1) * 4 + 2 + r) * UPC + 2 * j0);
+#pragma unroll
+            for (int c = 0; c < 4; ++c) { g[r][c] = bflo(raw[c]); v[r][c] = bfhi(raw[c]); }
+        }
+#pragma unroll
+        for (int j = 0; j < 2; ++j) {
+            const f32x4 cgv = wg[0] * g[j] + wg[1] * g[j + 1] + wg[2] * g[j + 2] + bg;
+            const f32x4 cvv = wv[0] * v[j] + wv[1] * v[j + 1] + wv[2] * v[j + 2] + bv;
             u32x2 o = {pack2(gelu_tanh(cgv[0]) * cvv[0], gelu_tanh(cgv[1]) * cvv[1]), pack2(gelu_tanh(cgv[2]) * cvv[2], gelu_tanh(cgv[3]) * cvv[3])};
-            *(u32x2*)(a + (size_t)(t0 + i) * DFF + j0) = o;
-            g2 = g1; v2 = v1; g1 = g0; v1 = v0;
+            *(u32x2*)(a + (size_t)(k * 64 + j) * DFF + j0) = o;
         }
     }
 }
@@ -641,9 +724,9 @@
     bf16_t* HB = (bf16_t*)(ws + WS_HB);
     const size_t Mc = p.Mc;
     unsigned char* R1 = ws + WS_CH; unsigned char* R2 = R1 + Mc * 16896; unsigned char* R3 = R2 + Mc * 2048; float* LSE = (float*)(R3 + Mc * 5120);
-    bf16_t* proj = (bf16_t*)R1; bf16_t* ubuf = (bf16_t*)R1; bf16_t* abuf = (bf16_t*)(R1 + Mc * 11264);
+    bf16_t* proj = (bf16_t*)R1; bf16_t* abuf = (bf16_t*)R1; bf16_t* edge = (bf16_t*)(R1 + Mc * 5632);
     bf16_t* zbuf = (bf16_t*)R2; bf16_t* hb2 = (bf16_t*)R2;
-    bf16_t* oab = (bf16_t*)R3; bf16_t* og = (bf16_t*)(R3 + Mc * 2048); float* mix = (float*)R3;
+    bf16_t* oab = (bf16_t*)R3; bf16_t* og = (bf16_t*)(R3 + Mc * 2048); bf16_t* mix = (bf16_t*)R3;
     if (step == 0) {
         if (!PH_EN(100)) return;
         rowpass(p.x_in, nullptr, nullptr, nullptr, HB, NTOK);
@@ -657,21 +740,20 @@
     case 0: if (PH_EN(0)) { pg8::Gemm g{HB + row0 * DM, (const bf16_t*)(ws + W_IN), (int)Mc, INC, DM, DM}; S.init((int)Mc, INC, gridDim.x, opaque_bid());
               pg8::EpiProj E{proj, p.pos + row0}; pg8::gemm_phase(lds, g, S, E); } break;
     case 1: if (PH_EN(1)) attn_phase(p, l, proj, oab, og, LSE, lds); break;
-    case 2: if (PH_EN(2)) combine_phase(p, og, LSE, oab); break;
-    case 3: if (PH_EN(3)) { pg8::Gemm g{oab, (const bf16_t*)(ws + W_A), (int)Mc, DM, 512, DM}; S.init((int)Mc, DM, gridDim.x, opaque_bid());
-              pg8::EpiGate<0> E{zbuf, proj, 6144}; pg8::gemm_phase(lds, g, S, E); } break;
-    case 4: if (PH_EN(4)) { pg8::Gemm g{oab + 512, (const bf16_t*)(ws + W_B), (int)Mc, DM, 512, DM}; S.init((int)Mc, DM, gridDim.x, opaque_bid());
+    case 2: if (PH_EN(2)) { pg8::Gemm g{oab, (const bf16_t*)(ws + W_A), (int)Mc, DM, 512, DM}; S.init((int)Mc, DM, gridDim.x, opaque_bid());
+              pg8::EpiGate<0> E{zbuf, proj, 6144}; pg8::gemm_phase(lds, g, S, E); combine_phase(p, og, LSE, oab); } break;
+    case 3: if (PH_EN(3)) { pg8::Gemm g{oab + 512, (const bf16_t*)(ws + W_B), (int)Mc, DM, 512, DM}; S.init((int)Mc, DM, gridDim.x, opaque_bid());
               pg8::EpiGate<1> E{zbuf, proj, 7168}; pg8::gemm_phase(lds, g, S, E); } break;
-    case 5: if (PH_EN(5)) { pg8::Gemm g{zbuf, (const bf16_t*)(ws + W_MIX), (int)Mc, DM, DM, DM}; S.init((int)Mc, DM, gridDim.x, opaque_bid());
-              pg8::EpiF32 E{mix, DM}; pg8::gemm_phase(lds, g, S, E); } break;
-    case 6: if (PH_EN(6)) rowpass((l == 0 ? p.x_in : p.out) + row0 * DM, mix, p.post_mix_g + l * DM, p.out + row0 * DM, hb2, (int)Mc); break;
-    case 7: if (PH_EN(7)) { pg8::Gemm g{hb2, (const bf16_t*)(ws + W_UP), (int)Mc, UPC, DM, DM}; S.init((int)Mc, UPC, gridDim.x, opaque_bid());
-              pg8::EpiBf16 E{ubuf, UPC}; pg8::gemm_phase(lds, g, S, E); } break;
-    case 8: if (PH_EN(8)) convglu_phase(p, l, ubuf, abuf); break;
-    case 9: if (PH_EN(9)) { pg8::Gemm g{abuf, (const bf16_t*)(ws + W_DOWN), (int)Mc, DM, DFF, DFF}; S.init((int)Mc, DM, gridDim.x, opaque_bid());
-              pg8::EpiF32 E{mix, DM}; pg8::gemm_phase(lds, g, S, E); } break;
-    case 10: if (PH_EN(10)) { rowpass(p.out + row0 * DM, mix, p.post_ffn_g + l * DM, p.out + row0 * DM, (l + 1 < DEPTH) ? HB + row0 * DM : nullptr, (int)Mc);
-             if (c == p.nchunk - 1 && l + 1 < DEPTH) convert_weights(p, l + 1, lds); }
+    case 4: if (PH_EN(4)) { pg8::Gemm g{zbuf, (const bf16_t*)(ws + W_MIX), (int)Mc, DM, DM, DM}; S.init((int)Mc, DM, gridDim.x, opaque_bid());
+              pg8::EpiBf16 E{mix, DM}; pg8::gemm_phase(lds, g, S, E); } break;
+    case 5: if (PH_EN(5)) rowpass((l == 0 ? p.x_in : p.out) + row0 * DM, mix, p.post_mix_g + l * DM, p.out + row0 * DM, hb2, (int)Mc); break;
+    case 6: if (PH_EN(6)) { pg8::Gemm g{hb2, (const bf16_t*)(ws + W_UP), (int)Mc, UPC, DM, DM}; S.init((int)Mc, UPC, gridDim.x, opaque_bid());
+              pg8::EpiConvGlu E{abuf, edge, p.conv_w + (size_t)l * 3 * UPC, p.conv_b + (size_t)l * UPC}; pg8::gemm_phase(lds, g, S, E); } break;
+    case 7: if (PH_EN(7)) convfix_phase(p, l, edge, abuf); break;
+    case 8: if (PH_EN(8)) { pg8::Gemm g{abuf, (const bf16_t*)(ws + W_DOWN), (int)Mc, DM, DFF, DFF}; S.init((int)Mc, DM, gridDim.x, opaque_bid());
+              pg8::EpiBf16 E{mix, DM}; pg8::gemm_phase(lds, g, S, E); } break;
+    case 9: if (PH_EN(9)) { rowpass(p.out + row0 * DM, mix, p.post_ffn_g + l * DM, p.out + row0 * DM, (l + 1 < DEPTH) ? HB + row0 * DM : nullptr, (int)Mc);
+             if (c == p.nchunk - 1 && l + 1 < DEPTH) { convert_weights(p, l + 1, lds); if (MK_REP == 101) convert_weights(p, l + 1, lds); } }
              break;
     }
 }
@@ -689,6 +771,8 @@
     }
     for (int step = p.ph_lo; step < p.ph_hi; ++step) {
         run_step(p, step, lds);
+        if (MK_REP >= 0 && step > 0 && (step - 1) % NPH == MK_REP) { __syncthreads(); run_step(p, step, lds); }
+        if (MK_REP == 100 && step == 0) { __syncthreads(); run_step(p, step, lds); }
         if (COOP && step + 1 < p.ph_hi) {
             if (step == p.ph_lo) cg::this_grid().sync();
             else xcd_barrier(bar);
```

New measurement: 8.884 ms. -8.7%, faster.
